# Performance work log

Measured on AMD Instinct MI355X. Metric: run time of the kernel, lower is better.

The kernel has to match this reference:

```python
"""Hybrid decoder trunk: parallel gMLP chunked spatial gating and an RG-LRU recurrence, merged by sigmoid gates, followed by a convolutional gated FFN.

Input  x: (BATCH, SEQ, D_MODEL) float32.
Output  : (BATCH, SEQ, D_MODEL) = final RMSNorm of the residual stream after DEPTH layers.
Each layer:
  h = RMSNorm(x)
  [u | v | x_r | y_r | gA | gB] = h @ W_in            (one combined projection)
  A: y_a = gelu(u) * (tril(W_s) @_chunk LN(gelu(v)) + b_s), with 128-position chunks and 8 head groups
  B: y_b = RG-LRU(causal_conv4(x_r)) * gelu(y_r), with 16 block-diagonal heads
  x += (sigmoid(gA) * (y_a @ P_A) + sigmoid(gB) * (y_b @ P_B)) @ W_out
  x += W_down(gelu(c_g) * c_v), where [c_g | c_v] = causal_conv3(RMSNorm(x) @ W_up)
"""
import jax, jax.numpy as jnp
from jax import lax

D_MODEL = 4096
BATCH = 4
SEQ = 2048
DEPTH = 1

SG_WIDTH = 2048
SG_GROUPS = 8
SG_GROUP_DIM = SG_WIDTH // SG_GROUPS
CHUNK = 128
LRU_WIDTH = 4096
LRU_HEADS = 16
LRU_HEAD_DIM = LRU_WIDTH // LRU_HEADS
LRU_CONV = 4
LRU_C = 8.0
FFN_WIDTH = 3 * D_MODEL
FFN_CONV = 3
EPS = 1e-6
IN_SPLITS = [SG_WIDTH, 2 * SG_WIDTH, 2 * SG_WIDTH + LRU_WIDTH, 2 * SG_WIDTH + 2 * LRU_WIDTH,
             2 * SG_WIDTH + 2 * LRU_WIDTH + D_MODEL]
IN_COLS = 2 * SG_WIDTH + 2 * LRU_WIDTH + 2 * D_MODEL


def rmsnorm(x, g):
    xf = x.astype(jnp.float32)
    var = jnp.mean(xf * xf, axis=-1, keepdims=True)
    return (xf * lax.rsqrt(var + EPS) * g.astype(jnp.float32)).astype(x.dtype)


def layernorm(x, g, b):
    xf = x.astype(jnp.float32)
    mu = jnp.mean(xf, axis=-1, keepdims=True)
    xc = xf - mu
    var = jnp.mean(xc * xc, axis=-1, keepdims=True)
    return (xc * lax.rsqrt(var + EPS) * g.astype(jnp.float32) + b.astype(jnp.float32)).astype(x.dtype)


def causal_dwconv(x, w, b):
    K = w.shape[0]
    S = x.shape[1]
    xp = jnp.pad(x, ((0, 0), (K - 1, 0), (0, 0)))
    w = w.astype(x.dtype)
    out = xp[:, 0:S] * w[0]
    for k in range(1, K):
        out = out + xp[:, k:k + S] * w[k]
    return out + b.astype(x.dtype)


def spatial_gating(u, v, ln_g, ln_b, w_s, b_s):
    B, S, _ = u.shape
    vn = layernorm(v, ln_g, ln_b).reshape(B, S // CHUNK, CHUNK, SG_GROUPS, SG_GROUP_DIM)
    mask = jnp.tril(jnp.ones((CHUNK, CHUNK), dtype=bool))
    w = jnp.where(mask, w_s, 0.0).astype(vn.dtype)
    mixed = jnp.einsum('gts,bcsgd->bctgd', w, vn) + b_s.T.astype(vn.dtype)[:, :, None]
    return u * mixed.reshape(B, S, SG_WIDTH)


def rg_lru(x, w_a, b_a, w_x, b_x, lam):
    B, S, W = x.shape
    xf = x.astype(jnp.float32)
    xh = xf.reshape(B, S, LRU_HEADS, LRU_HEAD_DIM)
    rec_gate = jax.nn.sigmoid(jnp.einsum('bshi,hij->bshj', xh, w_a.astype(jnp.float32)).reshape(B, S, W)
                              + b_a.astype(jnp.float32))
    in_gate = jax.nn.sigmoid(jnp.einsum('bshi,hij->bshj', xh, w_x.astype(jnp.float32)).reshape(B, S, W)
                             + b_x.astype(jnp.float32))
    log_a = -LRU_C * rec_gate * jax.nn.softplus(-lam.astype(jnp.float32))
    a = jnp.exp(log_a)
    gated_x = jnp.sqrt(-jnp.expm1(2.0 * log_a)) * (in_gate * xf)

    def combine(left, right):
        a1, b1 = left
        a2, b2 = right
        return a1 * a2, a2 * b1 + b2

    _, h = lax.associative_scan(combine, (a, gated_x), axis=1)
    return h.astype(x.dtype)


def hybrid_layer(x, g_mix, w_in, sg_ln_g, sg_ln_b, sg_w, sg_b, lru_conv_w, lru_conv_b,
                 lru_wa, lru_ba, lru_wx, lru_bx, lru_lam, p_sg, p_lru, w_out,
                 g_ffn, w_up, ffn_conv_w, ffn_conv_b, w_down):
    h = rmsnorm(x, g_mix)
    proj = h @ w_in.astype(h.dtype)
    z_u, z_v, x_r, y_r, gate_a, gate_b = jnp.split(proj, IN_SPLITS, axis=-1)
    y_a = spatial_gating(jax.nn.gelu(z_u), jax.nn.gelu(z_v), sg_ln_g, sg_ln_b, sg_w, sg_b)
    x_r = causal_dwconv(x_r, lru_conv_w, lru_conv_b)
    y_b = rg_lru(x_r, lru_wa, lru_ba, lru_wx, lru_bx, lru_lam) * jax.nn.gelu(y_r)
    merged = (jax.nn.sigmoid(gate_a) * (y_a @ p_sg.astype(y_a.dtype))
              + jax.nn.sigmoid(gate_b) * (y_b @ p_lru.astype(y_b.dtype)))
    x = x + merged @ w_out.astype(merged.dtype)
    h = rmsnorm(x, g_ffn)
    up = causal_dwconv(h @ w_up.astype(h.dtype), ffn_conv_w, ffn_conv_b)
    c_gate, c_val = jnp.split(up, 2, axis=-1)
    x = x + (jax.nn.gelu(c_gate) * c_val) @ w_down.astype(up.dtype)
    return x


def setup_inputs(seed: int = 0) -> dict:
    key = jax.random.key(seed)
    ks = jax.random.split(key, 24)
    f32 = jnp.float32
    L = DEPTH

    def nrm(k, shape, scale):
        return jax.random.normal(k, shape, f32) * scale

    a0 = jax.random.uniform(ks[14], (L, LRU_WIDTH), f32, 0.9, 0.999)
    p = a0 ** (1.0 / LRU_C)
    lru_lam = jnp.log(p) - jnp.log1p(-p)
    return {
        "x": nrm(ks[0], (BATCH, SEQ, D_MODEL), 1.0),
        "g_mix": 1.0 + nrm(ks[1], (L, D_MODEL), 0.02),
        "w_in": nrm(ks[2], (L, D_MODEL, IN_COLS), D_MODEL ** -0.5),
        "sg_ln_g": 1.0 + nrm(ks[3], (L, SG_WIDTH), 0.02),
        "sg_ln_b": nrm(ks[4], (L, SG_WIDTH), 0.02),
        "sg_w": nrm(ks[5], (L, SG_GROUPS, CHUNK, CHUNK), CHUNK ** -0.5),
        "sg_b": 1.0 + nrm(ks[6], (L, SG_GROUPS, CHUNK), 0.02),
        "lru_conv_w": nrm(ks[7], (L, LRU_CONV, LRU_WIDTH), LRU_CONV ** -0.5),
        "lru_conv_b": nrm(ks[8], (L, LRU_WIDTH), 0.02),
        "lru_wa": nrm(ks[9], (L, LRU_HEADS, LRU_HEAD_DIM, LRU_HEAD_DIM), LRU_HEAD_DIM ** -0.5),
        "lru_ba": nrm(ks[10], (L, LRU_WIDTH), 0.02),
        "lru_wx": nrm(ks[11], (L, LRU_HEADS, LRU_HEAD_DIM, LRU_HEAD_DIM), LRU_HEAD_DIM ** -0.5),
        "lru_bx": nrm(ks[12], (L, LRU_WIDTH), 0.02),
        "lru_lam": lru_lam,
        "p_sg": nrm(ks[15], (L, SG_WIDTH, D_MODEL), SG_WIDTH ** -0.5),
        "p_lru": nrm(ks[16], (L, LRU_WIDTH, D_MODEL), LRU_WIDTH ** -0.5),
        "w_out": nrm(ks[17], (L, D_MODEL, D_MODEL), D_MODEL ** -0.5),
        "g_ffn": 1.0 + nrm(ks[18], (L, D_MODEL), 0.02),
        "w_up": nrm(ks[19], (L, D_MODEL, 2 * FFN_WIDTH), D_MODEL ** -0.5),
        "ffn_conv_w": nrm(ks[20], (L, FFN_CONV, 2 * FFN_WIDTH), FFN_CONV ** -0.5),
        "ffn_conv_b": nrm(ks[21], (L, 2 * FFN_WIDTH), 0.02),
        "w_down": nrm(ks[22], (L, FFN_WIDTH, D_MODEL), FFN_WIDTH ** -0.5),
        "g_final": 1.0 + nrm(ks[23], (D_MODEL,), 0.02),
    }


def reference(x, g_mix, w_in, sg_ln_g, sg_ln_b, sg_w, sg_b, lru_conv_w, lru_conv_b,
              lru_wa, lru_ba, lru_wx, lru_bx, lru_lam, p_sg, p_lru, w_out,
              g_ffn, w_up, ffn_conv_w, ffn_conv_b, w_down, g_final):
    for l in range(DEPTH):
        x = hybrid_layer(x, g_mix[l], w_in[l], sg_ln_g[l], sg_ln_b[l], sg_w[l], sg_b[l],
                         lru_conv_w[l], lru_conv_b[l], lru_wa[l], lru_ba[l], lru_wx[l], lru_bx[l],
                         lru_lam[l], p_sg[l], p_lru[l], w_out[l], g_ffn[l], w_up[l],
                         ffn_conv_w[l], ffn_conv_b[l], w_down[l])
    return rmsnorm(x, g_final)
```

## Files before the change

kernel.hip:

```cpp
#include <hip/hip_runtime.h>
#include <cstdio>
#include <cstdint>

#ifndef MK_N_LAUNCHES
#define MK_N_LAUNCHES 1
#endif

namespace pg8 {
#define PG8_LAS __attribute__((address_space(3)))
typedef unsigned short bf16_t;
typedef short bf16x8 __attribute__((ext_vector_type(8)));
typedef float f32x4 __attribute__((ext_vector_type(4)));
typedef unsigned u32x4 __attribute__((ext_vector_type(4)));
typedef unsigned u32x2 __attribute__((ext_vector_type(2)));
constexpr int BM = 256, BK = 64, HALF = 128, HTB = HALF * BK * 2  , STAGE_BYTES = 8 * HTB, NXCD = 8, WGM = 8;

__host__ __device__ __forceinline__ int lds_byte(int r, int c) { const int st = (r >> 4) * 2 + (c >> 5), rr = r & 15, cc = c & 31, ob = rr * 64 + cc * 2; return st * 1024 + (ob ^ (((ob >> 9) & 1) << 5)); }
__host__ __device__ __forceinline__ void stage_rc(int b, int& R, int& C) { const int st = b / 1024, sb = b % 1024, swz = sb ^ (((sb >> 9) & 1) << 5); R = (st >> 1) * 16 + swz / 64; C = (st & 1) * 32 + (swz % 64) / 2; }
__host__ __device__ __forceinline__ int perm32(int rho) { const int n = rho >> 4, i = rho & 15; return 8 * (i >> 2) + 4 * n + (i & 3); }

struct Unit { int pm, pn; };
struct Gemm { const bf16_t* A; const bf16_t* Bt; int M, N, K; };

struct StaticOrder {
    int nM, nN, nwg, G, c;
    __host__ __device__ void init(int M, int N, int G_, int c_) { nM = M / BM; nN = N / BM; nwg = nM * nN; G = G_; c = c_; }
    __host__ __device__ bool next(int i, Unit& u) const {
        const long L = (long)i * G + c; if (L >= nwg) return false;
        int wgid = (int)L; { const int q = nwg / NXCD, r = nwg % NXCD, xcd = wgid % NXCD, off = wgid / NXCD; wgid = (xcd < r ? xcd * (q + 1) : r * (q + 1) + (xcd - r) * q) + off; }
        const int nig = WGM * nN, gid = wgid / nig, fm = gid * WGM, gsz = (nM - fm) < WGM ? (nM - fm) : WGM;
        u.pm = fm + ((wgid % nig) % gsz); u.pn = (wgid % nig) / gsz; return true;
    }
    __device__ __forceinline__ void a_ready(const Unit&) const {}
    __device__ __forceinline__ void done(const Unit&) const {}
};

__device__ __forceinline__ unsigned cvt_pk_bf16(float lo, float hi) { unsigned r; asm volatile("v_cvt_pk_bf16_f32 %0, %1, %2" : "=v"(r) : "v"(lo), "v"(hi)); return r; }
__device__ __forceinline__ float bf_lo(unsigned w) { return __uint_as_float(w << 16); }
__device__ __forceinline__ float bf_hi(unsigned w) { return __uint_as_float(w & 0xffff0000u); }
__device__ __forceinline__ float sigmoid_f(float z) { return __builtin_amdgcn_rcpf(1.0f + __builtin_amdgcn_exp2f(-1.4426950409f * z)); }
__device__ __forceinline__ float gelu_tanh_f(float v) { const float z = 1.5957691216f * (v + 0.044715f * v * v * v); return v * sigmoid_f(z); }


struct EpiProj {
    static constexpr bool PERM = true, AFTER_DRAIN = false;
    bf16_t *GU, *GV, *XR, *GYR, *SGA, *SGB; float *vsum, *vsq;
    __device__ __forceinline__ void operator()(const f32x4 (&acc)[2][2][4][2], const Unit& u, int wr, int wc, int fr, int fq) const {
        const int pn = u.pn; bf16_t* base; int ldc, colt, act;
        if (pn < 8)       { base = GU;  ldc = 2048; colt = pn * 256;        act = 1; }
        else if (pn < 16) { base = GV;  ldc = 2048; colt = (pn - 8) * 256;  act = 1; }
        else if (pn < 32) { base = XR;  ldc = 4096; colt = (pn - 16) * 256; act = 0; }
        else if (pn < 48) { base = GYR; ldc = 4096; colt = (pn - 32) * 256; act = 1; }
        else if (pn < 64) { base = SGA; ldc = 4096; colt = (pn - 48) * 256; act = 2; }
        else              { base = SGB; ldc = 4096; colt = (pn - 64) * 256; act = 2; }
        const bool st = (pn >= 8) && (pn < 16);
        const int row0 = u.pm * BM + wr * 64 + fr, col0 = colt + wc * 32 + 8 * fq;
#pragma unroll
        for (int ai = 0; ai < 2; ++ai)
#pragma unroll
            for (int m = 0; m < 4; ++m) { const int row = row0 + ai * HALF + m * 16; bf16_t* rowp = base + (size_t)row * ldc + col0; float s = 0.f, q = 0.f;
#pragma unroll
                for (int bj = 0; bj < 2; ++bj) { f32x4 v0 = acc[ai][bj][m][0], v1 = acc[ai][bj][m][1];
                    if (act == 1) {
#pragma unroll
                        for (int j = 0; j < 4; ++j) { v0[j] = gelu_tanh_f(v0[j]); v1[j] = gelu_tanh_f(v1[j]); } }
                    else if (act == 2) {
#pragma unroll
                        for (int j = 0; j < 4; ++j) { v0[j] = sigmoid_f(v0[j]); v1[j] = sigmoid_f(v1[j]); } }
                    if (st) {
#pragma unroll
                        for (int j = 0; j < 4; ++j) { s += v0[j] + v1[j]; q += v0[j] * v0[j] + v1[j] * v1[j]; } }
                    u32x4 w; w.x = cvt_pk_bf16(v0[0], v0[1]); w.y = cvt_pk_bf16(v0[2], v0[3]); w.z = cvt_pk_bf16(v1[0], v1[1]); w.w = cvt_pk_bf16(v1[2], v1[3]);
                    *(u32x4*)(rowp + bj * HALF) = w; }
                if (st) { s += __shfl_xor(s, 16); s += __shfl_xor(s, 32); q += __shfl_xor(q, 16); q += __shfl_xor(q, 32);
                    if (fq == 0) { unsafeAtomicAdd(vsum + row, s); unsafeAtomicAdd(vsq + row, q); } } }
    }
};
struct EpiPA {
    static constexpr bool PERM = true, AFTER_DRAIN = false;
    const bf16_t* SG; float* M1;
    __device__ __forceinline__ void operator()(const f32x4 (&acc)[2][2][4][2], const Unit& u, int wr, int wc, int fr, int fq) const {
        const int row0 = u.pm * BM + wr * 64 + fr, col0 = u.pn * BM + wc * 32 + 8 * fq;
#pragma unroll
        for (int ai = 0; ai < 2; ++ai)
#pragma unroll
            for (int m = 0; m < 4; ++m) { const size_t off = (size_t)(row0 + ai * HALF + m * 16) * 4096 + col0;
#pragma unroll
                for (int bj = 0; bj < 2; ++bj) { const u32x4 g = *(const u32x4*)(SG + off + bj * HALF); const f32x4 a0 = acc[ai][bj][m][0], a1 = acc[ai][bj][m][1];
                    f32x4 o0, o1; o0[0] = a0[0] * bf_lo(g.x); o0[1] = a0[1] * bf_hi(g.x); o0[2] = a0[2] * bf_lo(g.y); o0[3] = a0[3] * bf_hi(g.y);
                    o1[0] = a1[0] * bf_lo(g.z); o1[1] = a1[1] * bf_hi(g.z); o1[2] = a1[2] * bf_lo(g.w); o1[3] = a1[3] * bf_hi(g.w);
                    *(f32x4*)(M1 + off + bj * HALF) = o0; *(f32x4*)(M1 + off + bj * HALF + 4) = o1; } }
    }
};
struct EpiPB {
    static constexpr bool PERM = true, AFTER_DRAIN = false;
    const bf16_t* SG; const float* M1; bf16_t* O;
    __device__ __forceinline__ void operator()(const f32x4 (&acc)[2][2][4][2], const Unit& u, int wr, int wc, int fr, int fq) const {
        const int row0 = u.pm * BM + wr * 64 + fr, col0 = u.pn * BM + wc * 32 + 8 * fq;
#pragma unroll
        for (int ai = 0; ai < 2; ++ai)
#pragma unroll
            for (int m = 0; m < 4; ++m) { const size_t off = (size_t)(row0 + ai * HALF + m * 16) * 4096 + col0;
#pragma unroll
                for (int bj = 0; bj < 2; ++bj) { const u32x4 g = *(const u32x4*)(SG + off + bj * HALF); const f32x4 a0 = acc[ai][bj][m][0], a1 = acc[ai][bj][m][1];
                    const f32x4 p0 = *(const f32x4*)(M1 + off + bj * HALF), p1 = *(const f32x4*)(M1 + off + bj * HALF + 4);
                    u32x4 w; w.x = cvt_pk_bf16(p0[0] + a0[0] * bf_lo(g.x), p0[1] + a0[1] * bf_hi(g.x)); w.y = cvt_pk_bf16(p0[2] + a0[2] * bf_lo(g.y), p0[3] + a0[3] * bf_hi(g.y));
                    w.z = cvt_pk_bf16(p1[0] + a1[0] * bf_lo(g.z), p1[1] + a1[1] * bf_hi(g.z)); w.w = cvt_pk_bf16(p1[2] + a1[2] * bf_lo(g.w), p1[3] + a1[3] * bf_hi(g.w));
                    *(u32x4*)(O + off + bj * HALF) = w; } }
    }
};
template <bool WITH_B> struct EpiResid {
    static constexpr bool PERM = true, AFTER_DRAIN = false;
    const float* XI; float* XO; bf16_t* XB; const float* gain; float* rowss;
    __device__ __forceinline__ void operator()(const f32x4 (&acc)[2][2][4][2], const Unit& u, int wr, int wc, int fr, int fq) const {
        const int row0 = u.pm * BM + wr * 64 + fr, col0 = u.pn * BM + wc * 32 + 8 * fq;
        f32x4 gv[2][2];
        if (WITH_B) {
#pragma unroll
            for (int bj = 0; bj < 2; ++bj) { gv[bj][0] = *(const f32x4*)(gain + col0 + bj * HALF); gv[bj][1] = *(const f32x4*)(gain + col0 + bj * HALF + 4); } }
#pragma unroll
        for (int ai = 0; ai < 2; ++ai)
#pragma unroll
            for (int m = 0; m < 4; ++m) { const int row = row0 + ai * HALF + m * 16; const size_t off = (size_t)row * 4096 + col0; float q = 0.f;
#pragma unroll
                for (int bj = 0; bj < 2; ++bj) { const f32x4 x0 = *(const f32x4*)(XI + off + bj * HALF) + acc[ai][bj][m][0], x1 = *(const f32x4*)(XI + off + bj * HALF + 4) + acc[ai][bj][m][1];
                    *(f32x4*)(XO + off + bj * HALF) = x0; *(f32x4*)(XO + off + bj * HALF + 4) = x1;
#pragma unroll
                    for (int j = 0; j < 4; ++j) q += x0[j] * x0[j] + x1[j] * x1[j];
                    if (WITH_B) { const f32x4 y0 = x0 * gv[bj][0], y1 = x1 * gv[bj][1]; u32x4 w; w.x = cvt_pk_bf16(y0[0], y0[1]); w.y = cvt_pk_bf16(y0[2], y0[3]); w.z = cvt_pk_bf16(y1[0], y1[1]); w.w = cvt_pk_bf16(y1[2], y1[3]);
                        *(u32x4*)(XB + off + bj * HALF) = w; } }
                q += __shfl_xor(q, 16); q += __shfl_xor(q, 32);
                if (fq == 0) unsafeAtomicAdd(rowss + row, q); }
    }
};
struct EpiUp {
    static constexpr bool PERM = true, AFTER_DRAIN = false;
    bf16_t* UP; const float* rowss;
    __device__ __forceinline__ void operator()(const f32x4 (&acc)[2][2][4][2], const Unit& u, int wr, int wc, int fr, int fq) const {
        const int row0 = u.pm * BM + wr * 64 + fr, col0 = u.pn * BM + wc * 32 + 8 * fq;
#pragma unroll
        for (int ai = 0; ai < 2; ++ai)
#pragma unroll
            for (int m = 0; m < 4; ++m) { const int row = row0 + ai * HALF + m * 16; const float rs = 1.0f / sqrtf(rowss[row] * (1.0f / 4096.0f) + 1e-6f); bf16_t* rowp = UP + (size_t)row * 24576 + col0;
#pragma unroll
                for (int bj = 0; bj < 2; ++bj) { const f32x4 v0 = acc[ai][bj][m][0] * rs, v1 = acc[ai][bj][m][1] * rs;
                    u32x4 w; w.x = cvt_pk_bf16(v0[0], v0[1]); w.y = cvt_pk_bf16(v0[2], v0[3]); w.z = cvt_pk_bf16(v1[0], v1[1]); w.w = cvt_pk_bf16(v1[2], v1[3]);
                    *(u32x4*)(rowp + bj * HALF) = w; } }
    }
};

template <class Epi, class Sched, bool ALIGN_EPI = false, bool SP2 = false>
__device__ __forceinline__ void gemm_phase(PG8_LAS unsigned char* lds, const Gemm g, const Sched& S, const Epi& E) {
    int tid = threadIdx.x; asm volatile("" : "+v"(tid));
    const int wid = __builtin_amdgcn_readfirstlane(tid >> 6), lane = tid & 63, wr = wid >> 2, wc = wid & 3, fr = lane & 15, fq = lane >> 4;
    const int K = g.K, nt = K / BK;
    unsigned voffA[2], voffB[2];
#pragma unroll
    for (int i = 0; i < 2; ++i) { int R, C; stage_rc(tid * 16 + i * 8192, R, C); const int Rb = Epi::PERM ? ((R & ~31) + perm32(R & 31)) : R;
        voffA[i] = (unsigned)(R * K + C) * 2u; voffB[i] = (unsigned)(Rb * K + C) * 2u; }
    const size_t kstep = (size_t)(BK * 2);
    const size_t hstep = (size_t)HALF * K * 2;
    const size_t tstep = 2 * hstep;
    const unsigned ldsw = (unsigned)wid * 1024u;
    const int aoff = lds_byte(wr * 64 + fr, fq * 8), boff = lds_byte(wc * 32 + fr, fq * 8);
#define PG8_SA(b, h) (((b) * 2 + (h)) * HTB)
#define PG8_SB(b, h) ((4 + (b) * 2 + (h)) * HTB)
#define PG8_STAGE(bufoff, gbase, voff) do { _Pragma("unroll") for (int _i = 0; _i < 2; ++_i) \
        __builtin_amdgcn_global_load_lds((const unsigned*)((const char*)(gbase) + (voff)[_i]), (PG8_LAS unsigned*)(lds + (bufoff) + ldsw + _i * 8192), 16, 0, 0); } while (0)
#define PG8_LDA(dst, b, h) do { _Pragma("unroll") for (int m = 0; m < 4; ++m) _Pragma("unroll") for (int k = 0; k < 2; ++k) dst[m][k] = *(const PG8_LAS bf16x8*)(lds + PG8_SA(b, h) + aoff + m * 2048 + k * 1024); } while (0)
#define PG8_LDB(dst, b, h) do { _Pragma("unroll") for (int n = 0; n < 2; ++n) _Pragma("unroll") for (int k = 0; k < 2; ++k) dst[n][k] = *(const PG8_LAS bf16x8*)(lds + PG8_SB(b, h) + boff + n * 2048 + k * 1024); } while (0)
#define PG8_MMA(ai, bj, At, Bt) do { __builtin_amdgcn_s_setprio(1); _Pragma("unroll") for (int m = 0; m < 4; ++m) _Pragma("unroll") for (int n = 0; n < 2; ++n) _Pragma("unroll") for (int k = 0; k < 2; ++k) \
        acc[ai][bj][m][n] = __builtin_amdgcn_mfma_f32_16x16x32_bf16(Bt[n][k], At[m][k], acc[ai][bj][m][n], 0, 0, 0); __builtin_amdgcn_s_setprio(0); } while (0)
#define PG8_WAIT_V(n) asm volatile("s_waitcnt vmcnt(" #n ")" ::: "memory")
#define PG8_WAIT_L(n) asm volatile("s_waitcnt lgkmcnt(" #n ")" ::: "memory")
#define PG8_BAR __builtin_amdgcn_s_barrier()
#define PG8_SCHED __builtin_amdgcn_sched_barrier(0)
    Unit cur, nxt; int ui = 0;
    if (!S.next(0, cur)) return;
    f32x4 acc[2][2][4][2];
#pragma unroll
    for (int a = 0; a < 2; ++a)
#pragma unroll
        for (int b = 0; b < 2; ++b)
#pragma unroll
            for (int m = 0; m < 4; ++m)
#pragma unroll
                for (int n = 0; n < 2; ++n) acc[a][b][m][n] = (f32x4){0.f, 0.f, 0.f, 0.f};
    bf16x8 At[4][2], B0[2][2], B1[2][2];
    const char* cA = (const char*)g.A + (size_t)cur.pm * tstep; const char* cB = (const char*)g.Bt + (size_t)cur.pn * tstep;
    S.a_ready(cur);
    if constexpr (SP2) {
        PG8_STAGE(PG8_SB(0, 0), cB, voffB); PG8_STAGE(PG8_SB(0, 1), cB + hstep, voffB); PG8_STAGE(PG8_SA(0, 0), cA, voffA); PG8_STAGE(PG8_SA(0, 1), cA + hstep, voffA);
        if (wr == 1) PG8_BAR;
        PG8_WAIT_V(2); PG8_BAR;
        PG8_STAGE(PG8_SB(1, 0), cB + kstep, voffB); PG8_STAGE(PG8_SA(1, 0), cA + kstep, voffA); PG8_STAGE(PG8_SB(1, 1), cB + hstep + kstep, voffB);
        PG8_WAIT_V(6); PG8_BAR;
    } else {
        PG8_STAGE(PG8_SB(0, 0), cB, voffB); PG8_STAGE(PG8_SA(0, 0), cA, voffA); PG8_STAGE(PG8_SB(0, 1), cB + hstep, voffB); PG8_STAGE(PG8_SA(0, 1), cA + hstep, voffA);
        if (wr == 1) PG8_BAR;
        PG8_WAIT_V(4); PG8_BAR;
        PG8_STAGE(PG8_SB(1, 0), cB + kstep, voffB); PG8_STAGE(PG8_SA(1, 0), cA + kstep, voffA); PG8_STAGE(PG8_SB(1, 1), cB + hstep + kstep, voffB);
        PG8_WAIT_V(6); PG8_BAR;
    }
    for (;;) {
        const bool has_next = S.next(ui + 1, nxt);
        const char* nA = has_next ? (const char*)g.A + (size_t)nxt.pm * tstep : cA; const char* nB = has_next ? (const char*)g.Bt + (size_t)nxt.pn * tstep : cB;
        for (int t = 0; t < nt; t += 2) {
            const bool last = (t == nt - 2);
            const char* a1 = cA + (size_t)(t + 1) * kstep;
            const char* a2 = last ? nA : cA + (size_t)(t + 2) * kstep; const char* b2 = last ? nB : cB + (size_t)(t + 2) * kstep;
            const char* a3 = a2 + kstep; const char* b3 = b2 + kstep;
            if (last && has_next) S.a_ready(nxt);
            if constexpr (SP2) {
            PG8_LDB(B0, 0, 0); PG8_LDB(B1, 0, 1); PG8_SCHED; PG8_LDA(At, 0, 0); PG8_STAGE(PG8_SA(1, 1), a1 + hstep, voffA);
            PG8_WAIT_V(8); PG8_WAIT_L(0); PG8_BAR; PG8_MMA(0, 0, At, B0); PG8_MMA(0, 1, At, B1); PG8_BAR; PG8_SCHED;
            PG8_LDA(At, 0, 1); PG8_STAGE(PG8_SB(0, 0), b2, voffB); PG8_STAGE(PG8_SB(0, 1), b2 + hstep, voffB); PG8_STAGE(PG8_SA(0, 0), a2, voffA);
            PG8_WAIT_V(8); PG8_WAIT_L(0); PG8_BAR; PG8_MMA(1, 0, At, B0); PG8_MMA(1, 1, At, B1); PG8_BAR; PG8_SCHED;
            PG8_LDB(B0, 1, 0); PG8_LDB(B1, 1, 1); PG8_SCHED; PG8_LDA(At, 1, 0); PG8_STAGE(PG8_SA(0, 1), a2 + hstep, voffA);
            PG8_WAIT_V(8); PG8_WAIT_L(0); PG8_BAR; PG8_MMA(0, 0, At, B0); PG8_MMA(0, 1, At, B1); PG8_BAR; PG8_SCHED;
            PG8_LDA(At, 1, 1); PG8_STAGE(PG8_SB(1, 0), b3, voffB); PG8_STAGE(PG8_SB(1, 1), b3 + hstep, voffB); PG8_STAGE(PG8_SA(1, 0), a3, voffA);
            PG8_WAIT_V(8); PG8_WAIT_L(0); PG8_BAR; PG8_MMA(1, 0, At, B0); PG8_MMA(1, 1, At, B1); PG8_BAR; PG8_SCHED;
            } else {
            PG8_LDB(B0, 0, 0); PG8_SCHED; PG8_LDA(At, 0, 0); PG8_STAGE(PG8_SA(1, 1), a1 + hstep, voffA);
            PG8_WAIT_L(8); PG8_BAR; PG8_WAIT_L(0); PG8_MMA(0, 0, At, B0); PG8_BAR; PG8_SCHED;
            PG8_LDB(B1, 0, 1); PG8_STAGE(PG8_SB(0, 0), b2, voffB);
            PG8_BAR; PG8_WAIT_L(0); PG8_MMA(0, 1, At, B1); PG8_BAR;
            PG8_LDA(At, 0, 1); PG8_STAGE(PG8_SA(0, 0), a2, voffA);
            PG8_BAR; PG8_WAIT_L(0); PG8_MMA(1, 0, At, B0); PG8_BAR; PG8_SCHED;
            PG8_STAGE(PG8_SB(0, 1), b2 + hstep, voffB);
            PG8_WAIT_V(6); PG8_BAR; PG8_MMA(1, 1, At, B1); PG8_BAR;
            PG8_LDB(B0, 1, 0); PG8_SCHED; PG8_LDA(At, 1, 0); PG8_STAGE(PG8_SA(0, 1), a2 + hstep, voffA);
            PG8_WAIT_L(8); PG8_BAR; PG8_WAIT_L(0); PG8_MMA(0, 0, At, B0); PG8_BAR; PG8_SCHED;
            PG8_LDB(B1, 1, 1); PG8_STAGE(PG8_SB(1, 0), b3, voffB);
            PG8_BAR; PG8_WAIT_L(0); PG8_MMA(0, 1, At, B1); PG8_BAR;
            PG8_LDA(At, 1, 1); PG8_STAGE(PG8_SA(1, 0), a3, voffA);
            PG8_BAR; PG8_WAIT_L(0); PG8_MMA(1, 0, At, B0); PG8_BAR; PG8_SCHED;
            PG8_STAGE(PG8_SB(1, 1), b3 + hstep, voffB);
            PG8_WAIT_V(6); PG8_BAR; PG8_MMA(1, 1, At, B1); PG8_BAR;
            }
        }
        if constexpr (ALIGN_EPI) { if (wr == 0) PG8_BAR; }
        E(acc, cur, wr, wc, fr, fq); S.done(cur);
        if (!has_next) break;
#pragma unroll
        for (int a = 0; a < 2; ++a)
#pragma unroll
            for (int b = 0; b < 2; ++b)
#pragma unroll
                for (int m = 0; m < 4; ++m)
#pragma unroll
                    for (int n = 0; n < 2; ++n) acc[a][b][m][n] = (f32x4){0.f, 0.f, 0.f, 0.f};
        cur = nxt; cA = nA; cB = nB; ++ui;
        if constexpr (ALIGN_EPI) { if (wr == 1) PG8_BAR; }
    }
    PG8_WAIT_V(0);
    if constexpr (!ALIGN_EPI) { if (wr == 0) PG8_BAR; }
    PG8_BAR;
#undef PG8_SA
#undef PG8_SB
#undef PG8_STAGE
#undef PG8_LDA
#undef PG8_LDB
#undef PG8_MMA
#undef PG8_WAIT_V
#undef PG8_WAIT_L
#undef PG8_BAR
#undef PG8_SCHED
}
}

#ifndef PG8_SP2
#define PG8_SP2 true
#endif
#ifndef PG8_ALIGN
#define PG8_ALIGN true
#endif

constexpr int NWAVES = 8;
constexpr int N_LAUNCHES = MK_N_LAUNCHES;
constexpr int NPH = 9;
constexpr int DM = 4096, SEQ = 2048, NB = 4, M = NB * SEQ;
constexpr int SGW = 2048, SGD = 256, CHUNK = 128;
constexpr int LW = 4096, LH = 16, LHD = 256;
constexpr int FFW = 12288, UPN = 2 * FFW, INC = 20480;
constexpr float EPS = 1e-6f;

constexpr size_t MiB = 1u << 20;
constexpr size_t WS_CTL = 0, CTL_ZERO_BYTES = 1 * MiB;
constexpr size_t WS_WIN = 2 * MiB, WS_WUP = 162 * MiB, WS_WDN = 354 * MiB, WS_PA = 450 * MiB, WS_PB = 466 * MiB, WS_WOUT = 498 * MiB, WS_WA = 530 * MiB, WS_WX = 532 * MiB;
constexpr size_t WS_H = 536 * MiB, WS_GU = 600 * MiB, WS_GV = 632 * MiB, WS_XR = 664 * MiB, WS_GYR = 728 * MiB, WS_SGA = 792 * MiB, WS_SGB = 856 * MiB;
constexpr size_t WS_YA = 920 * MiB, WS_YB = 952 * MiB, WS_M1 = 1016 * MiB, WS_MRG = 1144 * MiB, WS_X1 = 1208 * MiB, WS_X1B = 1336 * MiB, WS_END = 1400 * MiB;
constexpr size_t WS_UP = 536 * MiB;
constexpr size_t WS_G = 920 * MiB;
static_assert(WS_UP + (size_t)M * UPN * 2 <= WS_YA && WS_G + (size_t)M * FFW * 2 <= WS_MRG, "overlay map");
constexpr int CW_TMO = 0;
constexpr int CW_BAR = 4096;
constexpr int CW_VSUM = 16384, CW_VSQ = CW_VSUM + M, CW_RSS2 = CW_VSQ + M, CW_RSS3 = CW_RSS2 + M;
static_assert((CW_RSS3 + M) * 4 <= (int)CTL_ZERO_BYTES, "CTL words inside the memset region");

constexpr int LDS_BYTES = 155648;
constexpr int MISC_OFF = 154624;

#define LAS __attribute__((address_space(3)))
typedef unsigned short bf16;
typedef float f32x4 __attribute__((ext_vector_type(4)));
typedef unsigned u32x4 __attribute__((ext_vector_type(4)));
typedef unsigned u32x2 __attribute__((ext_vector_type(2)));
typedef short bf16x8 __attribute__((ext_vector_type(8)));
#define LDS_WAIT() asm volatile("s_waitcnt lgkmcnt(0)" ::: "memory")
#define VM_WAIT() asm volatile("s_waitcnt vmcnt(0)" ::: "memory")
using pg8::cvt_pk_bf16; using pg8::bf_lo; using pg8::bf_hi; using pg8::sigmoid_f; using pg8::gelu_tanh_f;

#define XB_TMO      128
#define XB_XCNT(j)  (256  + 64 * (j))
#define XB_XSUB(j)  (1280 + 64 * (j))
#define XB_XGEN(j)  (2304 + 64 * (j))
#define XB_TOP      3328
#define XB_TOPGEN   3392
#define XCD_BAR_WORDS 3456
#define XB_SPIN_CAP (1u << 18)
__device__ __forceinline__ unsigned xb_ld(unsigned* p)              { return __hip_atomic_load(p, __ATOMIC_RELAXED, __HIP_MEMORY_SCOPE_AGENT); }
__device__ __forceinline__ unsigned xb_add(unsigned* p, unsigned v) { return __hip_atomic_fetch_add(p, v, __ATOMIC_RELAXED, __HIP_MEMORY_SCOPE_AGENT); }
__device__ __forceinline__ unsigned xb_xcc_id() { return (unsigned)__builtin_amdgcn_s_getreg((3 << 11) | 20) & 0xFu; }
#define XB_SPIN(cond, bar) do { unsigned _sp = 0; while (cond) { __builtin_amdgcn_s_sleep(1); \
    if ((++_sp & 255u) == 0u) { if (xb_ld(&(bar)[XB_TMO])) break; if (_sp > XB_SPIN_CAP) { atomicAdd(&(bar)[XB_TMO], 1u); break; } } } } while (0)
struct XcdBarrier { unsigned* bar; unsigned x; volatile LAS unsigned* st; };
__device__ __forceinline__ XcdBarrier xcd_barrier_post(unsigned* bar, volatile LAS unsigned* st) {
    XcdBarrier b; b.bar = bar; b.x = xb_xcc_id(); b.st = st;
    if (threadIdx.x == 0) (void)xb_add(&bar[XB_XCNT(b.x)], 1u);
    return b;
}
__device__ __forceinline__ void xcd_barrier_complete(unsigned* bar, unsigned x, unsigned& nloc, unsigned& nx) {
    const unsigned G = gridDim.x * gridDim.y * gridDim.z;
    unsigned sum, cnt, mine, sp = 0u;
    for (;;) {
        sum = 0u; cnt = 0u; mine = 0u;
#pragma unroll
        for (unsigned j = 0; j < 16; ++j) { const unsigned c = xb_ld(&bar[XB_XCNT(j)]); sum += c; cnt += (c > 0u) ? 1u : 0u; mine = (j == x) ? c : mine; }
        if (sum == G) break;
        __builtin_amdgcn_s_sleep(1);
        if ((++sp & 255u) == 0u) { if (xb_ld(&bar[XB_TMO])) break; if (sp > XB_SPIN_CAP) { atomicAdd(&bar[XB_TMO], 1u); break; } }
    }
    nloc = mine > 0u ? mine : 1u; nx = cnt > 0u ? cnt : 1u;
}
__device__ __forceinline__ void xcd_barrier(const XcdBarrier& b) {
    asm volatile("s_waitcnt vmcnt(0)" ::: "memory");
    __syncthreads();
    if (threadIdx.x == 0) {
        unsigned* bar = b.bar;
        __builtin_amdgcn_s_waitcnt(0);
        unsigned nloc = b.st[0], nx = b.st[1];
        if (nloc == 0u) { xcd_barrier_complete(bar, b.x, nloc, nx); b.st[0] = nloc; b.st[1] = nx; }
        const unsigned old = xb_add(&bar[XB_XSUB(b.x)], 1u);
        const unsigned gen = old / nloc;
        if (old + 1u == (gen + 1u) * nloc) {
            __builtin_amdgcn_fence(__ATOMIC_RELEASE, "agent");
            asm volatile("s_waitcnt vmcnt(0)" ::: "memory");
            const unsigned og = xb_add(&bar[XB_TOP], 1u);
            const unsigned tg = og / nx;
            if (og + 1u == (tg + 1u) * nx) xb_add(&bar[XB_TOPGEN], 1u);
            else XB_SPIN(xb_ld(&bar[XB_TOPGEN]) == tg, bar);
            __builtin_amdgcn_fence(__ATOMIC_ACQUIRE, "agent");
            xb_add(&bar[XB_XGEN(b.x)], 1u);
            asm volatile("s_waitcnt vmcnt(0)" ::: "memory");
        } else {
            XB_SPIN(xb_ld(&bar[XB_XGEN(b.x)]) == gen, bar);
            __builtin_amdgcn_fence(__ATOMIC_ACQUIRE, "agent");
            asm volatile("s_waitcnt vmcnt(0)" ::: "memory");
        }
    }
    __syncthreads();
}

__device__ __forceinline__ int opaque_tid() { int t = threadIdx.x; asm volatile("" : "+v"(t)); return t; }
__device__ __forceinline__ float wave_sum(float v) {
#pragma unroll
    for (int o = 1; o < 64; o <<= 1) v += __shfl_xor(v, o);
    return v;
}
__device__ __forceinline__ void tr_tile(const float* __restrict__ W, int ldw, bf16* __restrict__ WT, int ldt, int k0, int n0, LAS unsigned* scr, int lane) {
    const int nl = (lane & 15) * 4, kq = lane >> 4;
    f32x4 v[16];
#pragma unroll
    for (int i = 0; i < 8; ++i)
#pragma unroll
        for (int h = 0; h < 2; ++h) v[2 * i + h] = *(const f32x4*)(W + (size_t)(k0 + 8 * i + 2 * kq + h) * ldw + n0 + nl);
#pragma unroll
    for (int i = 0; i < 8; ++i)
#pragma unroll
        for (int j = 0; j < 4; ++j) scr[(nl + j) * 33 + 4 * i + kq] = cvt_pk_bf16(v[2 * i][j], v[2 * i + 1][j]);
    LDS_WAIT(); asm volatile("" ::: "memory");
    const int c = lane & 7, nr = lane >> 3;
#pragma unroll
    for (int it = 0; it < 8; ++it) { const int n = 8 * it + nr; const LAS unsigned* s = scr + n * 33 + 4 * c;
        u32x4 o; o.x = s[0]; o.y = s[1]; o.z = s[2]; o.w = s[3];
        *(u32x4*)(WT + (size_t)(n0 + n) * ldt + k0 + 8 * c) = o; }
    LDS_WAIT(); asm volatile("" ::: "memory");
}

struct Args { const float* in[23]; float* out; unsigned char* ws; int ph_lo, ph_hi; };

__device__ __forceinline__ void p0_prologue(const Args& a, LAS unsigned char* lds, int vcu, int G) {
    const int tid = opaque_tid(), lane = tid & 63, wave = __builtin_amdgcn_readfirstlane(tid >> 6);
    unsigned char* ws = a.ws;
    LAS unsigned* scr = (LAS unsigned*)(lds + wave * 8448);
    const int gw = vcu * NWAVES + wave, NGW = G * NWAVES;
    constexpr int T_IN = (DM / 64) * (INC / 64), T_UP = (DM / 64) * (UPN / 64), T_DN = (FFW / 64) * (DM / 64), T_PA = (SGW / 64) * (DM / 64), T_PB = (LW / 64) * (DM / 64), T_WO = (DM / 64) * (DM / 64), T_G = LH * 16;
    constexpr int NT = T_IN + T_UP + T_DN + T_PA + T_PB + T_WO + 2 * T_G;
    for (int it = gw; it < NT; it += NGW) {
        int r = it;
        if (r < T_IN) { const int nb = INC / 64; tr_tile(a.in[2], INC, (bf16*)(ws + WS_WIN), DM, 64 * (r / nb), 64 * (r % nb), scr, lane); continue; } r -= T_IN;
        if (r < T_UP) { const int nb = UPN / 64; tr_tile(a.in[18], UPN, (bf16*)(ws + WS_WUP), DM, 64 * (r / nb), 64 * (r % nb), scr, lane); continue; } r -= T_UP;
        if (r < T_DN) { const int nb = DM / 64; tr_tile(a.in[21], DM, (bf16*)(ws + WS_WDN), FFW, 64 * (r / nb), 64 * (r % nb), scr, lane); continue; } r -= T_DN;
        if (r < T_PA) { const int nb = DM / 64; tr_tile(a.in[14], DM, (bf16*)(ws + WS_PA), SGW, 64 * (r / nb), 64 * (r % nb), scr, lane); continue; } r -= T_PA;
        if (r < T_PB) { const int nb = DM / 64; tr_tile(a.in[15], DM, (bf16*)(ws + WS_PB), LW, 64 * (r / nb), 64 * (r % nb), scr, lane); continue; } r -= T_PB;
        if (r < T_WO) { const int nb = DM / 64; tr_tile(a.in[16], DM, (bf16*)(ws + WS_WOUT), DM, 64 * (r / nb), 64 * (r % nb), scr, lane); continue; } r -= T_WO;
        if (r < T_G) { const int hd = r >> 4, t = r & 15; tr_tile(a.in[9] + (size_t)hd * LHD * LHD, LHD, (bf16*)(ws + WS_WA) + (size_t)hd * LHD * LHD, LHD, 64 * (t >> 2), 64 * (t & 3), scr, lane); continue; } r -= T_G;
        { const int hd = r >> 4, t = r & 15; tr_tile(a.in[11] + (size_t)hd * LHD * LHD, LHD, (bf16*)(ws + WS_WX) + (size_t)hd * LHD * LHD, LHD, 64 * (t >> 2), 64 * (t & 3), scr, lane); }
    }
    const float* x = a.in[0]; const f32x4* gm = (const f32x4*)a.in[1] + lane; bf16* H = (bf16*)(ws + WS_H);
    for (int m = gw; m < M; m += NGW) {
        const f32x4* xr = (const f32x4*)(x + (size_t)m * DM) + lane; f32x4 v[16]; float s = 0.f;
#pragma unroll
        for (int j = 0; j < 16; ++j) { v[j] = xr[64 * j]; s += (v[j][0] * v[j][0] + v[j][1] * v[j][1]) + (v[j][2] * v[j][2] + v[j][3] * v[j][3]); }
        const float rs = 1.0f / sqrtf(wave_sum(s) * (1.0f / DM) + EPS);
        u32x2* o = (u32x2*)(H + (size_t)m * DM) + lane;
#pragma unroll
        for (int j = 0; j < 16; ++j) { const f32x4 g = gm[64 * j]; u32x2 w; w.x = cvt_pk_bf16(v[j][0] * rs * g[0], v[j][1] * rs * g[1]); w.y = cvt_pk_bf16(v[j][2] * rs * g[2], v[j][3] * rs * g[3]); o[64 * j] = w; }
    }
}

constexpr int MA_PITCH = 272;
constexpr int MA_WT = 0, MA_VN = 128 * MA_PITCH;
__device__ __forceinline__ void mixer_a_unit(const Args& a, LAS unsigned char* lds, int unit) {
    const int tid = opaque_tid(), lane = tid & 63, wave = __builtin_amdgcn_readfirstlane(tid >> 6);
    unsigned char* ws = a.ws;
    const int g = unit & 7, bc = unit >> 3;
    const int R0 = bc * CHUNK, C0 = g * SGD;
    const bf16* GU = (const bf16*)(ws + WS_GU); const bf16* GV = (const bf16*)(ws + WS_GV); bf16* YA = (bf16*)(ws + WS_YA);
    const float* vsum = (const float*)(ws + WS_CTL) + CW_VSUM; const float* vsq = (const float*)(ws + WS_CTL) + CW_VSQ;
    { const int t = tid >> 2, sq = tid & 3; const float* src = a.in[5] + ((size_t)g * CHUNK + t) * CHUNK + 32 * sq;
#pragma unroll
      for (int i = 0; i < 4; ++i) { const f32x4 w0 = *(const f32x4*)(src + 8 * i), w1 = *(const f32x4*)(src + 8 * i + 4); const int s0 = 32 * sq + 8 * i;
          float e[8] = {w0[0], w0[1], w0[2], w0[3], w1[0], w1[1], w1[2], w1[3]};
#pragma unroll
          for (int j = 0; j < 8; ++j) e[j] = (s0 + j <= t) ? e[j] : 0.f;
          u32x4 o; o.x = cvt_pk_bf16(e[0], e[1]); o.y = cvt_pk_bf16(e[2], e[3]); o.z = cvt_pk_bf16(e[4], e[5]); o.w = cvt_pk_bf16(e[6], e[7]);
          *(LAS u32x4*)(lds + MA_WT + t * MA_PITCH + s0 * 2) = o; } }
    { const int s0 = 2 * lane; const int r0 = R0 + s0;
      const float mu0 = vsum[r0] * (1.0f / SGW), mu1 = vsum[r0 + 1] * (1.0f / SGW);
      const float rs0 = 1.0f / sqrtf(fmaxf(vsq[r0] * (1.0f / SGW) - mu0 * mu0, 0.f) + EPS), rs1 = 1.0f / sqrtf(fmaxf(vsq[r0 + 1] * (1.0f / SGW) - mu1 * mu1, 0.f) + EPS);
#pragma unroll
      for (int it = 0; it < 4; ++it) { const int cg = wave * 4 + it; const int col = C0 + 8 * cg;
          const u32x4 q0 = *(const u32x4*)(GV + (size_t)r0 * SGW + col), q1 = *(const u32x4*)(GV + (size_t)(r0 + 1) * SGW + col);
          const f32x4 lg0 = *(const f32x4*)(a.in[3] + col), lg1 = *(const f32x4*)(a.in[3] + col + 4), lb0 = *(const f32x4*)(a.in[4] + col), lb1 = *(const f32x4*)(a.in[4] + col + 4);
          const float x0[8] = {bf_lo(q0.x), bf_hi(q0.x), bf_lo(q0.y), bf_hi(q0.y), bf_lo(q0.z), bf_hi(q0.z), bf_lo(q0.w), bf_hi(q0.w)};
          const float x1[8] = {bf_lo(q1.x), bf_hi(q1.x), bf_lo(q1.y), bf_hi(q1.y), bf_lo(q1.z), bf_hi(q1.z), bf_lo(q1.w), bf_hi(q1.w)};
          const float lg[8] = {lg0[0], lg0[1], lg0[2], lg0[3], lg1[0], lg1[1], lg1[2], lg1[3]}, lb[8] = {lb0[0], lb0[1], lb0[2], lb0[3], lb1[0], lb1[1], lb1[2], lb1[3]};
#pragma unroll
          for (int j = 0; j < 8; ++j) { const float n0 = (x0[j] - mu0) * rs0 * lg[j] + lb[j], n1 = (x1[j] - mu1) * rs1 * lg[j] + lb[j];
              *(LAS unsigned*)(lds + MA_VN + (8 * cg + j) * MA_PITCH + 4 * lane) = cvt_pk_bf16(n0, n1); } } }
    LDS_WAIT(); __syncthreads();
    const int fr = lane & 15, fq = lane >> 4;
    f32x4 acc[8][2];
#pragma unroll
    for (int m = 0; m < 8; ++m) { acc[m][0] = (f32x4){0.f, 0.f, 0.f, 0.f}; acc[m][1] = (f32x4){0.f, 0.f, 0.f, 0.f}; }
#pragma unroll
    for (int ks = 0; ks < 4; ++ks) {
        bf16x8 vf[2];
#pragma unroll
        for (int n = 0; n < 2; ++n) vf[n] = *(const LAS bf16x8*)(lds + MA_VN + (32 * wave + 16 * n + fr) * MA_PITCH + (32 * ks + 8 * fq) * 2);
#pragma unroll
        for (int m = 0; m < 8; ++m) { if (32 * ks > 16 * m + 15) continue;
            const bf16x8 wf = *(const LAS bf16x8*)(lds + MA_WT + (16 * m + fr) * MA_PITCH + (32 * ks + 8 * fq) * 2);
#pragma unroll
            for (int n = 0; n < 2; ++n) acc[m][n] = __builtin_amdgcn_mfma_f32_16x16x32_bf16(vf[n], wf, acc[m][n], 0, 0, 0); }
    }
#pragma unroll
    for (int m = 0; m < 8; ++m) { const int t = 16 * m + fr; const float bs = a.in[6][g * CHUNK + t];
#pragma unroll
        for (int n = 0; n < 2; ++n) { const size_t off = (size_t)(R0 + t) * SGW + C0 + 32 * wave + 16 * n + 4 * fq; const u32x2 gu = *(const u32x2*)(GU + off);
            u32x2 o; o.x = cvt_pk_bf16(bf_lo(gu.x) * (acc[m][n][0] + bs), bf_hi(gu.x) * (acc[m][n][1] + bs)); o.y = cvt_pk_bf16(bf_lo(gu.y) * (acc[m][n][2] + bs), bf_hi(gu.y) * (acc[m][n][3] + bs));
            *(u32x2*)(YA + off) = o; } }
    __syncthreads();
}

constexpr int MB_XPITCH = 528;
constexpr int MB_XC = 0, MB_A = 128 * MB_XPITCH  , MB_G = MB_A + 128 * 65 * 4  , MB_SEG = MB_G + 128 * 65 * 4  , MB_CARRY = MB_SEG + 4096  , MB_CTAB = MB_CARRY + 256  ;
static_assert(MB_CTAB + 5 * 256 * 4 <= MISC_OFF, "mixer B LDS map");
__device__ __forceinline__ void mixer_b_unit(const Args& a, LAS unsigned char* lds, int unit) {
    const int tid = opaque_tid(), lane = tid & 63, wave = __builtin_amdgcn_readfirstlane(tid >> 6);
    unsigned char* ws = a.ws;
    const int q = unit & 3, hd = (unit >> 2) & 15, b = unit >> 6;
    const int HC = hd * LHD, OC = HC + 64 * q;
    const bf16* XR = (const bf16*)(ws + WS_XR); const bf16* GYR = (const bf16*)(ws + WS_GYR); bf16* YB = (bf16*)(ws + WS_YB);
    const bf16* WaT = (const bf16*)(ws + WS_WA) + (size_t)hd * LHD * LHD; const bf16* WxT = (const bf16*)(ws + WS_WX) + (size_t)hd * LHD * LHD;
    const int fr = lane & 15, fq = lane >> 4, cb = wave & 3, rh = wave >> 2;
    bf16x8 bfa[8], bfx[8];
#pragma unroll
    for (int ks = 0; ks < 8; ++ks) { const size_t o = (size_t)(64 * q + 16 * cb + fr) * LHD + 32 * ks + 8 * fq; bfa[ks] = *(const bf16x8*)(WaT + o); bfx[ks] = *(const bf16x8*)(WxT + o); }
    float ba[4], bx[4], sp[4];
#pragma unroll
    for (int e = 0; e < 4; ++e) { const int col = OC + 16 * cb + 4 * fq + e; ba[e] = a.in[10][col]; bx[e] = a.in[12][col]; sp[e] = log1pf(expf(-a.in[13][col])); }
    const int cg = tid & 31, rg = tid >> 5;
    LAS float* ctab = (LAS float*)(lds + MB_CTAB);
    for (int i = tid; i < 5 * LHD; i += NWAVES * 64) { const int k = i >> 8, c = i & 255; ctab[i] = (k < 4) ? a.in[7][(size_t)k * LW + HC + c] : a.in[8][HC + c]; }
    LAS float* abuf = (LAS float*)(lds + MB_A); LAS float* gbuf = (LAS float*)(lds + MB_G);
    LAS float* segP = (LAS float*)(lds + MB_SEG); LAS float* segH = segP + 512; LAS float* carry = (LAS float*)(lds + MB_CARRY);
    if (tid < 64) carry[tid] = 0.f;
    LDS_WAIT(); __syncthreads();
    for (int step = 0; step < SEQ / 128; ++step) {
        const int t0 = step * 128; const size_t rowbase = (size_t)b * SEQ + t0;
        { const int r0 = 8 * rg; u32x4 raw[11];
#pragma unroll
          for (int i = 0; i < 11; ++i) { const int tt = t0 + r0 - 3 + i; raw[i] = (tt >= 0) ? *(const u32x4*)(XR + ((size_t)b * SEQ + tt) * LW + HC + 8 * cg) : (u32x4){0u, 0u, 0u, 0u}; }
          f32x4 cw[5][2];
#pragma unroll
          for (int k = 0; k < 5; ++k) { cw[k][0] = *(const LAS f32x4*)(ctab + k * LHD + 8 * cg); cw[k][1] = *(const LAS f32x4*)(ctab + k * LHD + 8 * cg + 4); }
#pragma unroll
          for (int r = 0; r < 8; ++r) { float o[8];
#pragma unroll
              for (int j = 0; j < 8; ++j) o[j] = cw[4][j >> 2][j & 3];
#pragma unroll
              for (int k = 0; k < 4; ++k) { const u32x4 w = raw[r + k];
                  o[0] += cw[k][0][0] * bf_lo(w.x); o[1] += cw[k][0][1] * bf_hi(w.x); o[2] += cw[k][0][2] * bf_lo(w.y); o[3] += cw[k][0][3] * bf_hi(w.y);
                  o[4] += cw[k][1][0] * bf_lo(w.z); o[5] += cw[k][1][1] * bf_hi(w.z); o[6] += cw[k][1][2] * bf_lo(w.w); o[7] += cw[k][1][3] * bf_hi(w.w); }
              u32x4 p; p.x = cvt_pk_bf16(o[0], o[1]); p.y = cvt_pk_bf16(o[2], o[3]); p.z = cvt_pk_bf16(o[4], o[5]); p.w = cvt_pk_bf16(o[6], o[7]);
              *(LAS u32x4*)(lds + MB_XC + (r0 + r) * MB_XPITCH + 16 * cg) = p; } }
        LDS_WAIT(); __syncthreads();
        f32x4 ca[4], cx[4];
#pragma unroll
        for (int m = 0; m < 4; ++m) { ca[m] = (f32x4){0.f, 0.f, 0.f, 0.f}; cx[m] = (f32x4){0.f, 0.f, 0.f, 0.f}; }
#pragma unroll
        for (int ks = 0; ks < 8; ++ks)
#pragma unroll
            for (int m = 0; m < 4; ++m) { const bf16x8 af = *(const LAS bf16x8*)(lds + MB_XC + (64 * rh + 16 * m + fr) * MB_XPITCH + (32 * ks + 8 * fq) * 2);
                ca[m] = __builtin_amdgcn_mfma_f32_16x16x32_bf16(bfa[ks], af, ca[m], 0, 0, 0); cx[m] = __builtin_amdgcn_mfma_f32_16x16x32_bf16(bfx[ks], af, cx[m], 0, 0, 0); }
#pragma unroll
        for (int m = 0; m < 4; ++m) { const int r = 64 * rh + 16 * m + fr; const int cl = 16 * cb + 4 * fq;
            const u32x2 xw = *(const LAS u32x2*)(lds + MB_XC + r * MB_XPITCH + (64 * q + cl) * 2);
            const float xv[4] = {bf_lo(xw.x), bf_hi(xw.x), bf_lo(xw.y), bf_hi(xw.y)};
#pragma unroll
            for (int e = 0; e < 4; ++e) { const float rg_ = sigmoid_f(ca[m][e] + ba[e]), ig = sigmoid_f(cx[m][e] + bx[e]);
                const float la = -8.0f * rg_ * sp[e]; const float av = __builtin_amdgcn_exp2f(1.4426950409f * la);
                const float y = 2.0f * la;
                const float ser = -y * (1.0f + y * (0.5f + y * (0.16666667f + y * (0.041666668f + y * (0.0083333338f + y * 0.0013888889f)))));
                const float om = (y > -0.25f) ? ser : (1.0f - av * av);
                abuf[r * 65 + cl + e] = av; gbuf[r * 65 + cl + e] = sqrtf(om) * ig * xv[e]; } }
        LDS_WAIT(); __syncthreads();
        { const int col = lane, sg = wave; float P = 1.f, Hh = 0.f; float av[16], gv[16];
#pragma unroll
          for (int i = 0; i < 16; ++i) { av[i] = abuf[(16 * sg + i) * 65 + col]; gv[i] = gbuf[(16 * sg + i) * 65 + col]; }
#pragma unroll
          for (int i = 0; i < 16; ++i) { Hh = av[i] * Hh + gv[i]; P *= av[i]; }
          segP[sg * 64 + col] = P; segH[sg * 64 + col] = Hh;
          LDS_WAIT(); __syncthreads();
          float c = carry[col];
          for (int s = 0; s < sg; ++s) c = segP[s * 64 + col] * c + segH[s * 64 + col];
          const size_t gb = (rowbase + 16 * sg) * LW + OC + col;
          unsigned short yr[16];
#pragma unroll
          for (int i = 0; i < 16; ++i) yr[i] = GYR[gb + (size_t)i * LW];
#pragma unroll
          for (int i = 0; i < 16; ++i) { c = av[i] * c + gv[i]; const float y = c * __uint_as_float((unsigned)yr[i] << 16); YB[gb + (size_t)i * LW] = (bf16)(cvt_pk_bf16(y, 0.f) & 0xffffu); }
          __syncthreads();
          if (sg == 7) carry[col] = c;
        }
        LDS_WAIT(); __syncthreads();
    }
}

__device__ __forceinline__ void p6_convgate(const Args& a, int vcu, int G) {
    const int gt = vcu * (NWAVES * 64) + opaque_tid(), NT = G * NWAVES * 64;
    unsigned char* ws = a.ws; const bf16* UP = (const bf16*)(ws + WS_UP); bf16* Gb = (bf16*)(ws + WS_G);
    constexpr int NCG = FFW / 8, RB = 32, NITEM = NCG * (M / RB);
    const float* cw = a.in[19]; const float* cbv = a.in[20];
    for (int item = gt; item < NITEM; item += NT) {
        const int cg = item % NCG, rb = item / NCG; const int c0 = 8 * cg, row0 = rb * RB; const bool first = (row0 % SEQ) == 0;
        float wg[3][8], wv[3][8], bg[8], bv[8];
#pragma unroll
        for (int k = 0; k < 3; ++k) { const f32x4 g0 = *(const f32x4*)(cw + (size_t)k * UPN + c0), g1 = *(const f32x4*)(cw + (size_t)k * UPN + c0 + 4), v0 = *(const f32x4*)(cw + (size_t)k * UPN + FFW + c0), v1 = *(const f32x4*)(cw + (size_t)k * UPN + FFW + c0 + 4);
#pragma unroll
            for (int j = 0; j < 4; ++j) { wg[k][j] = g0[j]; wg[k][4 + j] = g1[j]; wv[k][j] = v0[j]; wv[k][4 + j] = v1[j]; } }
        { const f32x4 g0 = *(const f32x4*)(cbv + c0), g1 = *(const f32x4*)(cbv + c0 + 4), v0 = *(const f32x4*)(cbv + FFW + c0), v1 = *(const f32x4*)(cbv + FFW + c0 + 4);
#pragma unroll
          for (int j = 0; j < 4; ++j) { bg[j] = g0[j]; bg[4 + j] = g1[j]; bv[j] = v0[j]; bv[4 + j] = v1[j]; } }
        u32x4 g2 = {0u, 0u, 0u, 0u}, g1 = g2, v2 = g2, v1 = g2;
        if (!first) { g2 = *(const u32x4*)(UP + (size_t)(row0 - 2) * UPN + c0); g1 = *(const u32x4*)(UP + (size_t)(row0 - 1) * UPN + c0);
                      v2 = *(const u32x4*)(UP + (size_t)(row0 - 2) * UPN + FFW + c0); v1 = *(const u32x4*)(UP + (size_t)(row0 - 1) * UPN + FFW + c0); }
#pragma unroll 4
        for (int r = 0; r < RB; ++r) { const u32x4 g0 = *(const u32x4*)(UP + (size_t)(row0 + r) * UPN + c0), v0 = *(const u32x4*)(UP + (size_t)(row0 + r) * UPN + FFW + c0);
            const unsigned gw2[4] = {g2.x, g2.y, g2.z, g2.w}, gw1[4] = {g1.x, g1.y, g1.z, g1.w}, gw0[4] = {g0.x, g0.y, g0.z, g0.w}, vw2[4] = {v2.x, v2.y, v2.z, v2.w}, vw1[4] = {v1.x, v1.y, v1.z, v1.w}, vw0[4] = {v0.x, v0.y, v0.z, v0.w};
            float o[8];
#pragma unroll
            for (int p = 0; p < 4; ++p) {
                const float cgl = bg[2 * p] + wg[0][2 * p] * bf_lo(gw2[p]) + wg[1][2 * p] * bf_lo(gw1[p]) + wg[2][2 * p] * bf_lo(gw0[p]);
                const float cgh = bg[2 * p + 1] + wg[0][2 * p + 1] * bf_hi(gw2[p]) + wg[1][2 * p + 1] * bf_hi(gw1[p]) + wg[2][2 * p + 1] * bf_hi(gw0[p]);
                const float cvl = bv[2 * p] + wv[0][2 * p] * bf_lo(vw2[p]) + wv[1][2 * p] * bf_lo(vw1[p]) + wv[2][2 * p] * bf_lo(vw0[p]);
                const float cvh = bv[2 * p + 1] + wv[0][2 * p + 1] * bf_hi(vw2[p]) + wv[1][2 * p + 1] * bf_hi(vw1[p]) + wv[2][2 * p + 1] * bf_hi(vw0[p]);
                o[2 * p] = gelu_tanh_f(cgl) * cvl; o[2 * p + 1] = gelu_tanh_f(cgh) * cvh; }
            u32x4 w; w.x = cvt_pk_bf16(o[0], o[1]); w.y = cvt_pk_bf16(o[2], o[3]); w.z = cvt_pk_bf16(o[4], o[5]); w.w = cvt_pk_bf16(o[6], o[7]);
            *(u32x4*)(Gb + (size_t)(row0 + r) * FFW + c0) = w;
            g2 = g1; g1 = g0; v2 = v1; v1 = v0; }
    }
}

__device__ __forceinline__ void p8_final(const Args& a, int vcu, int G) {
    const int tid = opaque_tid(), lane = tid & 63, gw = vcu * NWAVES + __builtin_amdgcn_readfirstlane(tid >> 6), NGW = G * NWAVES;
    const float* rss = (const float*)(a.ws + WS_CTL) + CW_RSS3; const f32x4* gf = (const f32x4*)a.in[22] + lane;
    for (int m = gw; m < M; m += NGW) { const float rs = 1.0f / sqrtf(rss[m] * (1.0f / DM) + EPS); f32x4* o = (f32x4*)(a.out + (size_t)m * DM) + lane;
#pragma unroll
        for (int j = 0; j < 16; ++j) { const f32x4 v = o[64 * j], g = gf[64 * j]; o[64 * j] = v * rs * g; } }
}

__global__ void __launch_bounds__(NWAVES * 64, 2) hyb_fwd(Args args) {
    extern __shared__ __attribute__((aligned(16))) unsigned char lds_raw[];
    LAS unsigned char* lds = (LAS unsigned char*)lds_raw;
    volatile LAS unsigned* MISC = (volatile LAS unsigned*)(lds + MISC_OFF);
    const int tid = threadIdx.x;
    const int G = gridDim.x; const int bx = blockIdx.x; const int vcu = (G % 8 == 0) ? (bx % 8) * (G / 8) + bx / 8 : bx;
    unsigned char* ws = args.ws;
    unsigned* ctl = (unsigned*)(ws + WS_CTL);
    for (int u = tid; u < (LDS_BYTES - MISC_OFF) / 4; u += NWAVES * 64) ((LAS unsigned*)(lds + MISC_OFF))[u] = 0u;
    __syncthreads();
    XcdBarrier bar; bar.bar = ctl + CW_BAR; bar.x = 0; bar.st = nullptr;
    if (N_LAUNCHES == 1) bar = xcd_barrier_post(ctl + CW_BAR, MISC + 8);
#define GRID_BAR() do { if (N_LAUNCHES == 1) xcd_barrier(bar); } while (0)
    const int lo = args.ph_lo, hi = args.ph_hi;
#ifndef PH_MASK
#define PH_MASK 0x1ff
#endif
#define IN(k) (((PH_MASK >> (k)) & 1) && lo <= (k) && (k) < hi)
#define BOTH(k) (IN(k) && IN((k) + 1))
    float* fctl = (float*)ctl;

    if (IN(0)) { p0_prologue(args, lds, vcu, G); if (BOTH(0)) GRID_BAR(); }

    if (IN(1)) {
        pg8::Gemm g{(const bf16*)(ws + WS_H), (const bf16*)(ws + WS_WIN), M, INC, DM}; pg8::StaticOrder S; S.init(M, INC, G, bx);
        pg8::EpiProj E{(bf16*)(ws + WS_GU), (bf16*)(ws + WS_GV), (bf16*)(ws + WS_XR), (bf16*)(ws + WS_GYR), (bf16*)(ws + WS_SGA), (bf16*)(ws + WS_SGB), fctl + CW_VSUM, fctl + CW_VSQ};
        pg8::gemm_phase<pg8::EpiProj, pg8::StaticOrder, PG8_ALIGN, PG8_SP2>(lds, g, S, E);
        if (BOTH(1)) GRID_BAR();
    }

    if (IN(2)) {
        for (int u = bx; u < NB * LH * 4; u += G) mixer_b_unit(args, lds, u);
        for (int u = bx; u < NB * (SEQ / CHUNK) * 8; u += G) mixer_a_unit(args, lds, u);
        if (BOTH(2)) GRID_BAR();
    }

    if (IN(3)) {
        { pg8::Gemm g{(const bf16*)(ws + WS_YA), (const bf16*)(ws + WS_PA), M, DM, SGW}; pg8::StaticOrder S; S.init(M, DM, G, bx);
          pg8::EpiPA E{(const bf16*)(ws + WS_SGA), (float*)(ws + WS_M1)};
          pg8::gemm_phase<pg8::EpiPA, pg8::StaticOrder, PG8_ALIGN, PG8_SP2>(lds, g, S, E); }
        { pg8::Gemm g{(const bf16*)(ws + WS_YB), (const bf16*)(ws + WS_PB), M, DM, LW}; pg8::StaticOrder S; S.init(M, DM, G, bx);
          pg8::EpiPB E{(const bf16*)(ws + WS_SGB), (const float*)(ws + WS_M1), (bf16*)(ws + WS_MRG)};
          pg8::gemm_phase<pg8::EpiPB, pg8::StaticOrder, PG8_ALIGN, PG8_SP2>(lds, g, S, E); }
        if (BOTH(3)) GRID_BAR();
    }

    if (IN(4)) {
        pg8::Gemm g{(const bf16*)(ws + WS_MRG), (const bf16*)(ws + WS_WOUT), M, DM, DM}; pg8::StaticOrder S; S.init(M, DM, G, bx);
        pg8::EpiResid<true> E{args.in[0], (float*)(ws + WS_X1), (bf16*)(ws + WS_X1B), args.in[17], fctl + CW_RSS2};
        pg8::gemm_phase<pg8::EpiResid<true>, pg8::StaticOrder, PG8_ALIGN, PG8_SP2>(lds, g, S, E);
        if (BOTH(4)) GRID_BAR();
    }

    if (IN(5)) {
        pg8::Gemm g{(const bf16*)(ws + WS_X1B), (const bf16*)(ws + WS_WUP), M, UPN, DM}; pg8::StaticOrder S; S.init(M, UPN, G, bx);
        pg8::EpiUp E{(bf16*)(ws + WS_UP), fctl + CW_RSS2};
        pg8::gemm_phase<pg8::EpiUp, pg8::StaticOrder, PG8_ALIGN, PG8_SP2>(lds, g, S, E);
        if (BOTH(5)) GRID_BAR();
    }

    if (IN(6)) { p6_convgate(args, vcu, G); if (BOTH(6)) GRID_BAR(); }

    if (IN(7)) {
        pg8::Gemm g{(const bf16*)(ws + WS_G), (const bf16*)(ws + WS_WDN), M, DM, FFW}; pg8::StaticOrder S; S.init(M, DM, G, bx);
        pg8::EpiResid<false> E{(const float*)(ws + WS_X1), args.out, nullptr, nullptr, fctl + CW_RSS3};
        pg8::gemm_phase<pg8::EpiResid<false>, pg8::StaticOrder, PG8_ALIGN, PG8_SP2>(lds, g, S, E);
        if (BOTH(7)) GRID_BAR();
    }

    if (IN(8)) p8_final(args, vcu, G);
#undef IN
#undef BOTH
#undef GRID_BAR
}

extern "C" void kernel_launch(void* const* d_in, const int* in_sizes, int n_in, void* d_out, int out_size, void* d_ws, size_t ws_size, hipStream_t stream) {
    static int grid = 0;
    if (grid == 0) {
        if (n_in != 23 || out_size != M * DM || ws_size < WS_END) { fprintf(stderr, "kernel_launch: unexpected shapes (n_in %d, out %d, ws %zu)\n", n_in, out_size, ws_size); grid = -1; return; }
        int dev = 0, cus = 0, per_cu = 0;
        if (hipGetDevice(&dev) != hipSuccess || hipDeviceGetAttribute(&cus, hipDeviceAttributeMultiprocessorCount, dev) != hipSuccess) { grid = -1; return; }
        if (hipFuncSetAttribute((const void*)hyb_fwd, hipFuncAttributeMaxDynamicSharedMemorySize, LDS_BYTES) != hipSuccess) { fprintf(stderr, "kernel_launch: hipFuncSetAttribute failed\n"); grid = -1; return; }
        if (hipOccupancyMaxActiveBlocksPerMultiprocessor(&per_cu, (const void*)hyb_fwd, NWAVES * 64, LDS_BYTES) != hipSuccess || per_cu < 1) { fprintf(stderr, "kernel_launch: occupancy query says %d\n", per_cu); }
        (void)hipGetLastError();
        grid = cus;
    }
    if (grid < 0) return;
    (void)in_sizes;
    (void)hipMemsetAsync((char*)d_ws + WS_CTL, 0, CTL_ZERO_BYTES, stream);
    Args a{};
    for (int i = 0; i < 23; ++i) a.in[i] = (const float*)d_in[i];
    a.out = (float*)d_out; a.ws = (unsigned char*)d_ws;
    if (N_LAUNCHES == 1) { a.ph_lo = 0; a.ph_hi = NPH; hipLaunchKernelGGL(hyb_fwd, dim3(grid), dim3(NWAVES * 64), LDS_BYTES, stream, a); }
    else for (int p = 0; p < NPH; ++p) { a.ph_lo = p; a.ph_hi = p + 1; hipLaunchKernelGGL(hyb_fwd, dim3(grid), dim3(NWAVES * 64), LDS_BYTES, stream, a); }
}
```

Measured before the change: 4.330 ms.

## Fuse FFN causal conv and gelu gate into up-projection GEMM epilogue

```diff
diff --git a/kernel.hip b/kernel.hip
--- a/kernel.hip
+++ b/kernel.hip
@@ -43,7 +43,7 @@
 
 
 struct EpiProj {
-    static constexpr bool PERM = true, AFTER_DRAIN = false;
+    static constexpr bool PERM = true, AFTER_DRAIN = false, PERMA = false;
     bf16_t *GU, *GV, *XR, *GYR, *SGA, *SGB; float *vsum, *vsq;
     __device__ __forceinline__ void operator()(const f32x4 (&acc)[2][2][4][2], const Unit& u, int wr, int wc, int fr, int fq) const {
         const int pn = u.pn; bf16_t* base; int ldc, colt, act;
@@ -77,7 +77,7 @@
     }
 };
 struct EpiPA {
-    static constexpr bool PERM = true, AFTER_DRAIN = false;
+    static constexpr bool PERM = true, AFTER_DRAIN = false, PERMA = false;
     const bf16_t* SG; float* M1;
     __device__ __forceinline__ void operator()(const f32x4 (&acc)[2][2][4][2], const Unit& u, int wr, int wc, int fr, int fq) const {
         const int row0 = u.pm * BM + wr * 64 + fr, col0 = u.pn * BM + wc * 32 + 8 * fq;
@@ -93,7 +93,7 @@
     }
 };
 struct EpiPB {
-    static constexpr bool PERM = true, AFTER_DRAIN = false;
+    static constexpr bool PERM = true, AFTER_DRAIN = false, PERMA = false;
     const bf16_t* SG; const float* M1; bf16_t* O;
     __device__ __forceinline__ void operator()(const f32x4 (&acc)[2][2][4][2], const Unit& u, int wr, int wc, int fr, int fq) const {
         const int row0 = u.pm * BM + wr * 64 + fr, col0 = u.pn * BM + wc * 32 + 8 * fq;
@@ -110,7 +110,7 @@
     }
 };
 template <bool WITH_B> struct EpiResid {
-    static constexpr bool PERM = true, AFTER_DRAIN = false;
+    static constexpr bool PERM = true, AFTER_DRAIN = false, PERMA = false;
     const float* XI; float* XO; bf16_t* XB; const float* gain; float* rowss;
     __device__ __forceinline__ void operator()(const f32x4 (&acc)[2][2][4][2], const Unit& u, int wr, int wc, int fr, int fq) const {
         const int row0 = u.pm * BM + wr * 64 + fr, col0 = u.pn * BM + wc * 32 + 8 * fq;
@@ -133,19 +133,74 @@
                 if (fq == 0) unsafeAtomicAdd(rowss + row, q); }
     }
 };
-struct EpiUp {
-    static constexpr bool PERM = true, AFTER_DRAIN = false;
-    bf16_t* UP; const float* rowss;
-    __device__ __forceinline__ void operator()(const f32x4 (&acc)[2][2][4][2], const Unit& u, int wr, int wc, int fr, int fq) const {
-        const int row0 = u.pm * BM + wr * 64 + fr, col0 = u.pn * BM + wc * 32 + 8 * fq;
-#pragma unroll
-        for (int ai = 0; ai < 2; ++ai)
-#pragma unroll
-            for (int m = 0; m < 4; ++m) { const int row = row0 + ai * HALF + m * 16; const float rs = 1.0f / sqrtf(rowss[row] * (1.0f / 4096.0f) + 1e-6f); bf16_t* rowp = UP + (size_t)row * 24576 + col0;
-#pragma unroll
-                for (int bj = 0; bj < 2; ++bj) { const f32x4 v0 = acc[ai][bj][m][0] * rs, v1 = acc[ai][bj][m][1] * rs;
-                    u32x4 w; w.x = cvt_pk_bf16(v0[0], v0[1]); w.y = cvt_pk_bf16(v0[2], v0[3]); w.z = cvt_pk_bf16(v1[0], v1[1]); w.w = cvt_pk_bf16(v1[2], v1[3]);
-                    *(u32x4*)(rowp + bj * HALF) = w; } }
+__device__ __forceinline__ float dpp_shr1(float old, float x) { return __int_as_float(__builtin_amdgcn_update_dpp(__float_as_int(old), __float_as_int(x), 0x111, 0xf, 0xf, false)); }
+__device__ __forceinline__ float gelu_mul(float g, float v) {
+    const float t = g * (-2.3022082f + -0.10294324f * g * g);
+    return g * v * __builtin_amdgcn_rcpf(1.0f + __builtin_amdgcn_exp2f(t)); }
+struct EpiUpGate {
+    static constexpr bool PERM = true, AFTER_DRAIN = false, PERMA = true;
+    bf16_t* G; const float* rowss; const float* cw; const float* cb; float* HEAD; float* TAIL; PG8_LAS float* halo;
+    __device__ __forceinline__ void operator()(f32x4 (&acc)[2][2][4][2], const Unit& u, int wr, int wc, int fr, int fq) const {
+        const int row0 = u.pm * BM + wr * 64 + 4 * fr;
+        const int cbase = u.pn * 128 + wc * 32 + 8 * fq;
+        f32x4 wg[3], wv[3], bg, bv;
+#pragma unroll
+        for (int k = 0; k < 3; ++k) { wg[k] = *(const f32x4*)(cw + (size_t)k * 24576 + cbase); wv[k] = *(const f32x4*)(cw + (size_t)k * 24576 + 12288 + cbase); }
+        bg = *(const f32x4*)(cb + cbase); bv = *(const f32x4*)(cb + 12288 + cbase);
+#pragma unroll
+        for (int ai = 0; ai < 2; ++ai) { const f32x4 q = *(const f32x4*)(rowss + row0 + ai * HALF);
+#pragma unroll
+            for (int m = 0; m < 4; ++m) { const float rs = 1.0f / sqrtf(q[m] * (1.0f / 4096.0f) + 1e-6f);
+#pragma unroll
+                for (int bj = 0; bj < 2; ++bj) { acc[ai][bj][m][0] *= rs; acc[ai][bj][m][1] *= rs; } } }
+        const size_t tb = ((size_t)(u.pm * 96 + u.pn) * 2) * 256;
+#pragma unroll
+        for (int ai = 0; ai < 2; ++ai) { const int blk = 2 * ai + wr;
+            if (fr == 15) {
+#pragma unroll
+                for (int bj = 0; bj < 2; ++bj)
+#pragma unroll
+                    for (int n = 0; n < 2; ++n)
+#pragma unroll
+                        for (int mm = 0; mm < 2; ++mm) { const f32x4 v = acc[ai][bj][2 + mm][n];
+#pragma unroll
+                            for (int e = 0; e < 4; ++e) halo[((blk * 4 + wc) * 4 + fq) * 32 + (bj * 8 + n * 4 + e) * 2 + mm] = v[e];
+                            if (blk == 3) *(f32x4*)(TAIL + tb + (size_t)mm * 256 + bj * HALF + wc * 32 + 8 * fq + 4 * n) = v; } }
+            if (blk == 0 && fr == 0) {
+#pragma unroll
+                for (int bj = 0; bj < 2; ++bj)
+#pragma unroll
+                    for (int n = 0; n < 2; ++n)
+#pragma unroll
+                        for (int mm = 0; mm < 2; ++mm) *(f32x4*)(HEAD + tb + (size_t)mm * 256 + bj * HALF + wc * 32 + 8 * fq + 4 * n) = acc[0][bj][mm][n]; } }
+        asm volatile("s_waitcnt lgkmcnt(0)" ::: "memory"); __builtin_amdgcn_s_barrier(); asm volatile("" ::: "memory");
+#pragma unroll
+        for (int n = 0; n < 2; ++n) {
+            if (n == 1) {
+#pragma unroll
+                for (int k = 0; k < 3; ++k) { wg[k] = *(const f32x4*)(cw + (size_t)k * 24576 + cbase + 4); wv[k] = *(const f32x4*)(cw + (size_t)k * 24576 + 12288 + cbase + 4); }
+                bg = *(const f32x4*)(cb + cbase + 4); bv = *(const f32x4*)(cb + 12288 + cbase + 4); }
+#pragma unroll
+            for (int ai = 0; ai < 2; ++ai) { const int blk = 2 * ai + wr; const int pblk = blk > 0 ? blk - 1 : 0; const float hz = blk > 0 ? 1.0f : 0.0f;
+                f32x4 q2[2], q3[2];
+#pragma unroll
+                for (int bj = 0; bj < 2; ++bj) {
+                    const PG8_LAS f32x4* hp = (const PG8_LAS f32x4*)(halo + ((pblk * 4 + wc) * 4 + fq) * 32 + (bj * 8 + n * 4) * 2);
+                    const f32x4 ha = hp[0] * hz, hb = hp[1] * hz;
+                    q2[bj][0] = dpp_shr1(ha[0], acc[ai][bj][2][n][0]); q3[bj][0] = dpp_shr1(ha[1], acc[ai][bj][3][n][0]);
+                    q2[bj][1] = dpp_shr1(ha[2], acc[ai][bj][2][n][1]); q3[bj][1] = dpp_shr1(ha[3], acc[ai][bj][3][n][1]);
+                    q2[bj][2] = dpp_shr1(hb[0], acc[ai][bj][2][n][2]); q3[bj][2] = dpp_shr1(hb[1], acc[ai][bj][3][n][2]);
+                    q2[bj][3] = dpp_shr1(hb[2], acc[ai][bj][2][n][3]); q3[bj][3] = dpp_shr1(hb[3], acc[ai][bj][3][n][3]); }
+#pragma unroll
+                for (int m = 0; m < 4; ++m) { const int row = row0 + ai * HALF + m;
+                    const f32x4 s1g = (m == 0) ? q3[0] : acc[ai][0][m > 0 ? m - 1 : 0][n], s2g = (m == 0) ? q2[0] : (m == 1) ? q3[0] : acc[ai][0][m > 1 ? m - 2 : 0][n];
+                    const f32x4 s1v = (m == 0) ? q3[1] : acc[ai][1][m > 0 ? m - 1 : 0][n], s2v = (m == 0) ? q2[1] : (m == 1) ? q3[1] : acc[ai][1][m > 1 ? m - 2 : 0][n];
+                    const f32x4 cgt = bg + wg[0] * s2g + wg[1] * s1g + wg[2] * acc[ai][0][m][n], cvl = bv + wv[0] * s2v + wv[1] * s1v + wv[2] * acc[ai][1][m][n];
+                    float o[4];
+#pragma unroll
+                    for (int e = 0; e < 4; ++e) o[e] = gelu_mul(cgt[e], cvl[e]);
+                    u32x2 w; w.x = cvt_pk_bf16(o[0], o[1]); w.y = cvt_pk_bf16(o[2], o[3]);
+                    *(u32x2*)(G + (size_t)row * 12288 + cbase + 4 * n) = w; } } }
     }
 };
 
@@ -157,7 +212,8 @@
     unsigned voffA[2], voffB[2];
 #pragma unroll
     for (int i = 0; i < 2; ++i) { int R, C; stage_rc(tid * 16 + i * 8192, R, C); const int Rb = Epi::PERM ? ((R & ~31) + perm32(R & 31)) : R;
-        voffA[i] = (unsigned)(R * K + C) * 2u; voffB[i] = (unsigned)(Rb * K + C) * 2u; }
+        const int Ra = Epi::PERMA ? ((R & 64) + 4 * (R & 15) + ((R >> 4) & 3)) : R;
+        voffA[i] = (unsigned)(Ra * K + C) * 2u; voffB[i] = (unsigned)(Rb * K + C) * 2u; }
     const size_t kstep = (size_t)(BK * 2);
     const size_t hstep = (size_t)HALF * K * 2;
     const size_t tstep = 2 * hstep;
@@ -290,16 +346,17 @@
 constexpr size_t WS_WIN = 2 * MiB, WS_WUP = 162 * MiB, WS_WDN = 354 * MiB, WS_PA = 450 * MiB, WS_PB = 466 * MiB, WS_WOUT = 498 * MiB, WS_WA = 530 * MiB, WS_WX = 532 * MiB;
 constexpr size_t WS_H = 536 * MiB, WS_GU = 600 * MiB, WS_GV = 632 * MiB, WS_XR = 664 * MiB, WS_GYR = 728 * MiB, WS_SGA = 792 * MiB, WS_SGB = 856 * MiB;
 constexpr size_t WS_YA = 920 * MiB, WS_YB = 952 * MiB, WS_M1 = 1016 * MiB, WS_MRG = 1144 * MiB, WS_X1 = 1208 * MiB, WS_X1B = 1336 * MiB, WS_END = 1400 * MiB;
-constexpr size_t WS_UP = 536 * MiB;
+constexpr size_t WS_HEAD = 536 * MiB, WS_TAIL = 544 * MiB;
 constexpr size_t WS_G = 920 * MiB;
-static_assert(WS_UP + (size_t)M * UPN * 2 <= WS_YA && WS_G + (size_t)M * FFW * 2 <= WS_MRG, "overlay map");
+static_assert(WS_TAIL + (size_t)32 * 96 * 2 * 256 * 4 <= WS_GU && WS_G + (size_t)M * FFW * 2 <= WS_MRG, "overlay map");
 constexpr int CW_TMO = 0;
 constexpr int CW_BAR = 4096;
-constexpr int CW_VSUM = 16384, CW_VSQ = CW_VSUM + M, CW_RSS2 = CW_VSQ + M, CW_RSS3 = CW_RSS2 + M;
-static_assert((CW_RSS3 + M) * 4 <= (int)CTL_ZERO_BYTES, "CTL words inside the memset region");
+constexpr int CW_VSUM = 16384, CW_VSQ = CW_VSUM + M, CW_RSS2 = CW_VSQ + M, CW_RSS3 = CW_RSS2 + M, CW_DUMMY = CW_RSS3 + M;
+static_assert((CW_DUMMY + 2 * M) * 4 <= (int)CTL_ZERO_BYTES, "CTL words inside the memset region");
 
 constexpr int LDS_BYTES = 155648;
 constexpr int MISC_OFF = 154624;
+constexpr int HALO_OFF = 131072;
 
 #define LAS __attribute__((address_space(3)))
 typedef unsigned short bf16;
@@ -309,6 +366,7 @@
 typedef short bf16x8 __attribute__((ext_vector_type(8)));
 #define LDS_WAIT() asm volatile("s_waitcnt lgkmcnt(0)" ::: "memory")
 #define VM_WAIT() asm volatile("s_waitcnt vmcnt(0)" ::: "memory")
+#define LDS_BARRIER() do { asm volatile("s_waitcnt lgkmcnt(0)" ::: "memory"); __builtin_amdgcn_s_barrier(); asm volatile("" ::: "memory"); } while (0)
 using pg8::cvt_pk_bf16; using pg8::bf_lo; using pg8::bf_hi; using pg8::sigmoid_f; using pg8::gelu_tanh_f;
 
 #define XB_TMO      128
@@ -378,7 +436,7 @@
     for (int o = 1; o < 64; o <<= 1) v += __shfl_xor(v, o);
     return v;
 }
-__device__ __forceinline__ void tr_tile(const float* __restrict__ W, int ldw, bf16* __restrict__ WT, int ldt, int k0, int n0, LAS unsigned* scr, int lane) {
+__device__ __forceinline__ void tr_tile(const float* __restrict__ W, int ldw, bf16* __restrict__ WT, int ldt, int k0, int n0, int dn0, LAS unsigned* scr, int lane) {
     const int nl = (lane & 15) * 4, kq = lane >> 4;
     f32x4 v[16];
 #pragma unroll
@@ -394,7 +452,7 @@
 #pragma unroll
     for (int it = 0; it < 8; ++it) { const int n = 8 * it + nr; const LAS unsigned* s = scr + n * 33 + 4 * c;
         u32x4 o; o.x = s[0]; o.y = s[1]; o.z = s[2]; o.w = s[3];
-        *(u32x4*)(WT + (size_t)(n0 + n) * ldt + k0 + 8 * c) = o; }
+        *(u32x4*)(WT + (size_t)(dn0 + n) * ldt + k0 + 8 * c) = o; }
     LDS_WAIT(); asm volatile("" ::: "memory");
 }
 
@@ -409,14 +467,15 @@
     constexpr int NT = T_IN + T_UP + T_DN + T_PA + T_PB + T_WO + 2 * T_G;
     for (int it = gw; it < NT; it += NGW) {
         int r = it;
-        if (r < T_IN) { const int nb = INC / 64; tr_tile(a.in[2], INC, (bf16*)(ws + WS_WIN), DM, 64 * (r / nb), 64 * (r % nb), scr, lane); continue; } r -= T_IN;
-        if (r < T_UP) { const int nb = UPN / 64; tr_tile(a.in[18], UPN, (bf16*)(ws + WS_WUP), DM, 64 * (r / nb), 64 * (r % nb), scr, lane); continue; } r -= T_UP;
-        if (r < T_DN) { const int nb = DM / 64; tr_tile(a.in[21], DM, (bf16*)(ws + WS_WDN), FFW, 64 * (r / nb), 64 * (r % nb), scr, lane); continue; } r -= T_DN;
-        if (r < T_PA) { const int nb = DM / 64; tr_tile(a.in[14], DM, (bf16*)(ws + WS_PA), SGW, 64 * (r / nb), 64 * (r % nb), scr, lane); continue; } r -= T_PA;
-        if (r < T_PB) { const int nb = DM / 64; tr_tile(a.in[15], DM, (bf16*)(ws + WS_PB), LW, 64 * (r / nb), 64 * (r % nb), scr, lane); continue; } r -= T_PB;
-        if (r < T_WO) { const int nb = DM / 64; tr_tile(a.in[16], DM, (bf16*)(ws + WS_WOUT), DM, 64 * (r / nb), 64 * (r % nb), scr, lane); continue; } r -= T_WO;
-        if (r < T_G) { const int hd = r >> 4, t = r & 15; tr_tile(a.in[9] + (size_t)hd * LHD * LHD, LHD, (bf16*)(ws + WS_WA) + (size_t)hd * LHD * LHD, LHD, 64 * (t >> 2), 64 * (t & 3), scr, lane); continue; } r -= T_G;
-        { const int hd = r >> 4, t = r & 15; tr_tile(a.in[11] + (size_t)hd * LHD * LHD, LHD, (bf16*)(ws + WS_WX) + (size_t)hd * LHD * LHD, LHD, 64 * (t >> 2), 64 * (t & 3), scr, lane); }
+        if (r < T_IN) { const int nb = INC / 64; tr_tile(a.in[2], INC, (bf16*)(ws + WS_WIN), DM, 64 * (r / nb), 64 * (r % nb), 64 * (r % nb), scr, lane); continue; } r -= T_IN;
+        if (r < T_UP) { const int nb = UPN / 64; const int n0 = 64 * (r % nb); const int ch = (n0 < FFW) ? n0 : n0 - FFW; const int dn0 = (ch >> 7) * 256 + (ch & 127) + ((n0 < FFW) ? 0 : 128);
+          tr_tile(a.in[18], UPN, (bf16*)(ws + WS_WUP), DM, 64 * (r / nb), n0, dn0, scr, lane); continue; } r -= T_UP;
+        if (r < T_DN) { const int nb = DM / 64; tr_tile(a.in[21], DM, (bf16*)(ws + WS_WDN), FFW, 64 * (r / nb), 64 * (r % nb), 64 * (r % nb), scr, lane); continue; } r -= T_DN;
+        if (r < T_PA) { const int nb = DM / 64; tr_tile(a.in[14], DM, (bf16*)(ws + WS_PA), SGW, 64 * (r / nb), 64 * (r % nb), 64 * (r % nb), scr, lane); continue; } r -= T_PA;
+        if (r < T_PB) { const int nb = DM / 64; tr_tile(a.in[15], DM, (bf16*)(ws + WS_PB), LW, 64 * (r / nb), 64 * (r % nb), 64 * (r % nb), scr, lane); continue; } r -= T_PB;
+        if (r < T_WO) { const int nb = DM / 64; tr_tile(a.in[16], DM, (bf16*)(ws + WS_WOUT), DM, 64 * (r / nb), 64 * (r % nb), 64 * (r % nb), scr, lane); continue; } r -= T_WO;
+        if (r < T_G) { const int hd = r >> 4, t = r & 15; tr_tile(a.in[9] + (size_t)hd * LHD * LHD, LHD, (bf16*)(ws + WS_WA) + (size_t)hd * LHD * LHD, LHD, 64 * (t >> 2), 64 * (t & 3), 64 * (t & 3), scr, lane); continue; } r -= T_G;
+        { const int hd = r >> 4, t = r & 15; tr_tile(a.in[11] + (size_t)hd * LHD * LHD, LHD, (bf16*)(ws + WS_WX) + (size_t)hd * LHD * LHD, LHD, 64 * (t >> 2), 64 * (t & 3), 64 * (t & 3), scr, lane); }
     }
     const float* x = a.in[0]; const f32x4* gm = (const f32x4*)a.in[1] + lane; bf16* H = (bf16*)(ws + WS_H);
     for (int m = gw; m < M; m += NGW) {
@@ -486,8 +545,9 @@
 }
 
 constexpr int MB_XPITCH = 528;
-constexpr int MB_XC = 0, MB_A = 128 * MB_XPITCH  , MB_G = MB_A + 128 * 65 * 4  , MB_SEG = MB_G + 128 * 65 * 4  , MB_CARRY = MB_SEG + 4096  , MB_CTAB = MB_CARRY + 256  ;
+constexpr int MB_XC = 0, MB_AG = 128 * MB_XPITCH  , MB_CTAB = MB_AG + 128 * 65 * 8  ;
 static_assert(MB_CTAB + 5 * 256 * 4 <= MISC_OFF, "mixer B LDS map");
+typedef float f32x2 __attribute__((ext_vector_type(2)));
 __device__ __forceinline__ void mixer_b_unit(const Args& a, LAS unsigned char* lds, int unit) {
     const int tid = opaque_tid(), lane = tid & 63, wave = __builtin_amdgcn_readfirstlane(tid >> 6);
     unsigned char* ws = a.ws;
@@ -501,20 +561,21 @@
     for (int ks = 0; ks < 8; ++ks) { const size_t o = (size_t)(64 * q + 16 * cb + fr) * LHD + 32 * ks + 8 * fq; bfa[ks] = *(const bf16x8*)(WaT + o); bfx[ks] = *(const bf16x8*)(WxT + o); }
     float ba[4], bx[4], sp[4];
 #pragma unroll
-    for (int e = 0; e < 4; ++e) { const int col = OC + 16 * cb + 4 * fq + e; ba[e] = a.in[10][col]; bx[e] = a.in[12][col]; sp[e] = log1pf(expf(-a.in[13][col])); }
+    for (int e = 0; e < 4; ++e) { const int col = OC + 16 * cb + 4 * fq + e; ba[e] = a.in[10][col]; bx[e] = a.in[12][col]; sp[e] = -8.0f * log1pf(expf(-a.in[13][col])); }
     const int cg = tid & 31, rg = tid >> 5;
     LAS float* ctab = (LAS float*)(lds + MB_CTAB);
     for (int i = tid; i < 5 * LHD; i += NWAVES * 64) { const int k = i >> 8, c = i & 255; ctab[i] = (k < 4) ? a.in[7][(size_t)k * LW + HC + c] : a.in[8][HC + c]; }
-    LAS float* abuf = (LAS float*)(lds + MB_A); LAS float* gbuf = (LAS float*)(lds + MB_G);
-    LAS float* segP = (LAS float*)(lds + MB_SEG); LAS float* segH = segP + 512; LAS float* carry = (LAS float*)(lds + MB_CARRY);
-    if (tid < 64) carry[tid] = 0.f;
+    LAS f32x2* ag = (LAS f32x2*)(lds + MB_AG);
+    const int c8 = lane & 7, rgp = lane >> 3;
+    float carry = 0.f;
+    const bf16* xrp = XR + ((size_t)b * SEQ + 8 * rg) * LW + HC + 8 * cg;
+    u32x4 raw[11];
+#pragma unroll
+    for (int i = 0; i < 11; ++i) raw[i] = (8 * rg - 3 + i >= 0) ? *(const u32x4*)(xrp + (ptrdiff_t)(i - 3) * LW) : (u32x4){0u, 0u, 0u, 0u};
     LDS_WAIT(); __syncthreads();
     for (int step = 0; step < SEQ / 128; ++step) {
         const int t0 = step * 128; const size_t rowbase = (size_t)b * SEQ + t0;
-        { const int r0 = 8 * rg; u32x4 raw[11];
-#pragma unroll
-          for (int i = 0; i < 11; ++i) { const int tt = t0 + r0 - 3 + i; raw[i] = (tt >= 0) ? *(const u32x4*)(XR + ((size_t)b * SEQ + tt) * LW + HC + 8 * cg) : (u32x4){0u, 0u, 0u, 0u}; }
-          f32x4 cw[5][2];
+        { f32x4 cw[5][2];
 #pragma unroll
           for (int k = 0; k < 5; ++k) { cw[k][0] = *(const LAS f32x4*)(ctab + k * LHD + 8 * cg); cw[k][1] = *(const LAS f32x4*)(ctab + k * LHD + 8 * cg + 4); }
 #pragma unroll
@@ -526,82 +587,64 @@
                   o[0] += cw[k][0][0] * bf_lo(w.x); o[1] += cw[k][0][1] * bf_hi(w.x); o[2] += cw[k][0][2] * bf_lo(w.y); o[3] += cw[k][0][3] * bf_hi(w.y);
                   o[4] += cw[k][1][0] * bf_lo(w.z); o[5] += cw[k][1][1] * bf_hi(w.z); o[6] += cw[k][1][2] * bf_lo(w.w); o[7] += cw[k][1][3] * bf_hi(w.w); }
               u32x4 p; p.x = cvt_pk_bf16(o[0], o[1]); p.y = cvt_pk_bf16(o[2], o[3]); p.z = cvt_pk_bf16(o[4], o[5]); p.w = cvt_pk_bf16(o[6], o[7]);
-              *(LAS u32x4*)(lds + MB_XC + (r0 + r) * MB_XPITCH + 16 * cg) = p; } }
-        LDS_WAIT(); __syncthreads();
-        f32x4 ca[4], cx[4];
-#pragma unroll
-        for (int m = 0; m < 4; ++m) { ca[m] = (f32x4){0.f, 0.f, 0.f, 0.f}; cx[m] = (f32x4){0.f, 0.f, 0.f, 0.f}; }
-#pragma unroll
-        for (int ks = 0; ks < 8; ++ks)
-#pragma unroll
-            for (int m = 0; m < 4; ++m) { const bf16x8 af = *(const LAS bf16x8*)(lds + MB_XC + (64 * rh + 16 * m + fr) * MB_XPITCH + (32 * ks + 8 * fq) * 2);
-                ca[m] = __builtin_amdgcn_mfma_f32_16x16x32_bf16(bfa[ks], af, ca[m], 0, 0, 0); cx[m] = __builtin_amdgcn_mfma_f32_16x16x32_bf16(bfx[ks], af, cx[m], 0, 0, 0); }
-#pragma unroll
-        for (int m = 0; m < 4; ++m) { const int r = 64 * rh + 16 * m + fr; const int cl = 16 * cb + 4 * fq;
-            const u32x2 xw = *(const LAS u32x2*)(lds + MB_XC + r * MB_XPITCH + (64 * q + cl) * 2);
-            const float xv[4] = {bf_lo(xw.x), bf_hi(xw.x), bf_lo(xw.y), bf_hi(xw.y)};
-#pragma unroll
-            for (int e = 0; e < 4; ++e) { const float rg_ = sigmoid_f(ca[m][e] + ba[e]), ig = sigmoid_f(cx[m][e] + bx[e]);
-                const float la = -8.0f * rg_ * sp[e]; const float av = __builtin_amdgcn_exp2f(1.4426950409f * la);
-                const float y = 2.0f * la;
-                const float ser = -y * (1.0f + y * (0.5f + y * (0.16666667f + y * (0.041666668f + y * (0.0083333338f + y * 0.0013888889f)))));
-                const float om = (y > -0.25f) ? ser : (1.0f - av * av);
-                abuf[r * 65 + cl + e] = av; gbuf[r * 65 + cl + e] = sqrtf(om) * ig * xv[e]; } }
-        LDS_WAIT(); __syncthreads();
-        { const int col = lane, sg = wave; float P = 1.f, Hh = 0.f; float av[16], gv[16];
-#pragma unroll
-          for (int i = 0; i < 16; ++i) { av[i] = abuf[(16 * sg + i) * 65 + col]; gv[i] = gbuf[(16 * sg + i) * 65 + col]; }
-#pragma unroll
-          for (int i = 0; i < 16; ++i) { Hh = av[i] * Hh + gv[i]; P *= av[i]; }
-          segP[sg * 64 + col] = P; segH[sg * 64 + col] = Hh;
-          LDS_WAIT(); __syncthreads();
-          float c = carry[col];
-          for (int s = 0; s < sg; ++s) c = segP[s * 64 + col] * c + segH[s * 64 + col];
-          const size_t gb = (rowbase + 16 * sg) * LW + OC + col;
-          unsigned short yr[16];
-#pragma unroll
-          for (int i = 0; i < 16; ++i) yr[i] = GYR[gb + (size_t)i * LW];
-#pragma unroll
-          for (int i = 0; i < 16; ++i) { c = av[i] * c + gv[i]; const float y = c * __uint_as_float((unsigned)yr[i] << 16); YB[gb + (size_t)i * LW] = (bf16)(cvt_pk_bf16(y, 0.f) & 0xffffu); }
-          __syncthreads();
-          if (sg == 7) carry[col] = c;
-        }
-        LDS_WAIT(); __syncthreads();
-    }
-}
-
-__device__ __forceinline__ void p6_convgate(const Args& a, int vcu, int G) {
+              *(LAS u32x4*)(lds + MB_XC + (8 * rg + r) * MB_XPITCH + 16 * cg) = p; } }
+        if (step + 1 < SEQ / 128) {
+#pragma unroll
+            for (int i = 0; i < 11; ++i) raw[i] = *(const u32x4*)(xrp + (ptrdiff_t)(t0 + 128 + i - 3) * LW); }
+        const size_t gb = (rowbase + 16 * rgp) * LW + OC + 8 * wave + c8;
+        unsigned short yr[16];
+#pragma unroll
+        for (int i = 0; i < 16; ++i) yr[i] = GYR[gb + (size_t)i * LW];
+        LDS_BARRIER();
+        { f32x4 ca[4], cx[4];
+#pragma unroll
+          for (int m = 0; m < 4; ++m) { ca[m] = (f32x4){0.f, 0.f, 0.f, 0.f}; cx[m] = (f32x4){0.f, 0.f, 0.f, 0.f}; }
+#pragma unroll
+          for (int ks = 0; ks < 8; ++ks)
+#pragma unroll
+              for (int m = 0; m < 4; ++m) { const bf16x8 af = *(const LAS bf16x8*)(lds + MB_XC + (64 * rh + 16 * m + fr) * MB_XPITCH + (32 * ks + 8 * fq) * 2);
+                  ca[m] = __builtin_amdgcn_mfma_f32_16x16x32_bf16(bfa[ks], af, ca[m], 0, 0, 0); cx[m] = __builtin_amdgcn_mfma_f32_16x16x32_bf16(bfx[ks], af, cx[m], 0, 0, 0); }
+#pragma unroll
+          for (int m = 0; m < 4; ++m) { const int r = 64 * rh + 16 * m + fr; const int cl = 16 * cb + 4 * fq;
+              const u32x2 xw = *(const LAS u32x2*)(lds + MB_XC + r * MB_XPITCH + (64 * q + cl) * 2);
+              const float xv[4] = {bf_lo(xw.x), bf_hi(xw.x), bf_lo(xw.y), bf_hi(xw.y)};
+#pragma unroll
+              for (int e = 0; e < 4; ++e) { const float rgt = sigmoid_f(ca[m][e] + ba[e]), ig = sigmoid_f(cx[m][e] + bx[e]);
+                  const float la = rgt * sp[e]; const float av = __builtin_amdgcn_exp2f(1.4426950409f * la);
+                  const float y = 2.0f * la;
+                  const float om = (y > -0.0625f) ? -y * (1.0f + y * (0.5f + y * (0.16666667f + y * 0.041666668f))) : (1.0f - av * av);
+                  ag[r * 65 + cl + e] = (f32x2){av, __builtin_amdgcn_sqrtf(om) * ig * xv[e]}; } } }
+        LDS_BARRIER();
+        { f32x2 v[16]; float P = 1.f, Hh = 0.f;
+#pragma unroll
+          for (int i = 0; i < 16; ++i) { v[i] = ag[(16 * rgp + i) * 65 + 8 * wave + c8]; Hh = v[i].x * Hh + v[i].y; P *= v[i].x; }
+#pragma unroll
+          for (int d = 8; d < 64; d <<= 1) { const float Pp = __shfl_up(P, d), Hp = __shfl_up(Hh, d); if (lane >= d) { Hh = P * Hp + Hh; P = P * Pp; } }
+          const float Pe = __shfl_up(P, 8), He = __shfl_up(Hh, 8);
+          float c = (rgp == 0) ? carry : (Pe * carry + He);
+          const float Pt = __shfl(P, 56 + c8), Ht = __shfl(Hh, 56 + c8);
+          carry = Pt * carry + Ht;
+#pragma unroll
+          for (int i = 0; i < 16; ++i) { c = v[i].x * c + v[i].y; const float y = c * __uint_as_float((unsigned)yr[i] << 16); YB[gb + (size_t)i * LW] = (bf16)(cvt_pk_bf16(y, 0.f) & 0xffffu); } }
+    }
+    __syncthreads();
+}
+
+__device__ __forceinline__ void p6_fixup(const Args& a, int vcu, int G) {
     const int gt = vcu * (NWAVES * 64) + opaque_tid(), NT = G * NWAVES * 64;
-    unsigned char* ws = a.ws; const bf16* UP = (const bf16*)(ws + WS_UP); bf16* Gb = (bf16*)(ws + WS_G);
-    constexpr int NCG = FFW / 8, RB = 32, NITEM = NCG * (M / RB);
+    unsigned char* ws = a.ws; const float* HEAD = (const float*)(ws + WS_HEAD); const float* TAIL = (const float*)(ws + WS_TAIL); bf16* Gb = (bf16*)(ws + WS_G);
     const float* cw = a.in[19]; const float* cbv = a.in[20];
-    for (int item = gt; item < NITEM; item += NT) {
-        const int cg = item % NCG, rb = item / NCG; const int c0 = 8 * cg, row0 = rb * RB; const bool first = (row0 % SEQ) == 0;
-        float wg[3][8], wv[3][8], bg[8], bv[8];
-#pragma unroll
-        for (int k = 0; k < 3; ++k) { const f32x4 g0 = *(const f32x4*)(cw + (size_t)k * UPN + c0), g1 = *(const f32x4*)(cw + (size_t)k * UPN + c0 + 4), v0 = *(const f32x4*)(cw + (size_t)k * UPN + FFW + c0), v1 = *(const f32x4*)(cw + (size_t)k * UPN + FFW + c0 + 4);
-#pragma unroll
-            for (int j = 0; j < 4; ++j) { wg[k][j] = g0[j]; wg[k][4 + j] = g1[j]; wv[k][j] = v0[j]; wv[k][4 + j] = v1[j]; } }
-        { const f32x4 g0 = *(const f32x4*)(cbv + c0), g1 = *(const f32x4*)(cbv + c0 + 4), v0 = *(const f32x4*)(cbv + FFW + c0), v1 = *(const f32x4*)(cbv + FFW + c0 + 4);
-#pragma unroll
-          for (int j = 0; j < 4; ++j) { bg[j] = g0[j]; bg[4 + j] = g1[j]; bv[j] = v0[j]; bv[4 + j] = v1[j]; } }
-        u32x4 g2 = {0u, 0u, 0u, 0u}, g1 = g2, v2 = g2, v1 = g2;
-        if (!first) { g2 = *(const u32x4*)(UP + (size_t)(row0 - 2) * UPN + c0); g1 = *(const u32x4*)(UP + (size_t)(row0 - 1) * UPN + c0);
-                      v2 = *(const u32x4*)(UP + (size_t)(row0 - 2) * UPN + FFW + c0); v1 = *(const u32x4*)(UP + (size_t)(row0 - 1) * UPN + FFW + c0); }
-#pragma unroll 4
-        for (int r = 0; r < RB; ++r) { const u32x4 g0 = *(const u32x4*)(UP + (size_t)(row0 + r) * UPN + c0), v0 = *(const u32x4*)(UP + (size_t)(row0 + r) * UPN + FFW + c0);
-            const unsigned gw2[4] = {g2.x, g2.y, g2.z, g2.w}, gw1[4] = {g1.x, g1.y, g1.z, g1.w}, gw0[4] = {g0.x, g0.y, g0.z, g0.w}, vw2[4] = {v2.x, v2.y, v2.z, v2.w}, vw1[4] = {v1.x, v1.y, v1.z, v1.w}, vw0[4] = {v0.x, v0.y, v0.z, v0.w};
-            float o[8];
-#pragma unroll
-            for (int p = 0; p < 4; ++p) {
-                const float cgl = bg[2 * p] + wg[0][2 * p] * bf_lo(gw2[p]) + wg[1][2 * p] * bf_lo(gw1[p]) + wg[2][2 * p] * bf_lo(gw0[p]);
-                const float cgh = bg[2 * p + 1] + wg[0][2 * p + 1] * bf_hi(gw2[p]) + wg[1][2 * p + 1] * bf_hi(gw1[p]) + wg[2][2 * p + 1] * bf_hi(gw0[p]);
-                const float cvl = bv[2 * p] + wv[0][2 * p] * bf_lo(vw2[p]) + wv[1][2 * p] * bf_lo(vw1[p]) + wv[2][2 * p] * bf_lo(vw0[p]);
-                const float cvh = bv[2 * p + 1] + wv[0][2 * p + 1] * bf_hi(vw2[p]) + wv[1][2 * p + 1] * bf_hi(vw1[p]) + wv[2][2 * p + 1] * bf_hi(vw0[p]);
-                o[2 * p] = gelu_tanh_f(cgl) * cvl; o[2 * p + 1] = gelu_tanh_f(cgh) * cvh; }
-            u32x4 w; w.x = cvt_pk_bf16(o[0], o[1]); w.y = cvt_pk_bf16(o[2], o[3]); w.z = cvt_pk_bf16(o[4], o[5]); w.w = cvt_pk_bf16(o[6], o[7]);
-            *(u32x4*)(Gb + (size_t)(row0 + r) * FFW + c0) = w;
-            g2 = g1; g1 = g0; v2 = v1; v1 = v0; }
+    for (int item = gt; item < 32 * 96 * 128; item += NT) {
+        const int jj = item & 127, t = item >> 7, pn = t % 96, pm = t / 96; const int c = 128 * pn + jj;
+        const float* hb = HEAD + ((size_t)(pm * 96 + pn) * 2) * 256;
+        const float h0g = hb[jj], h1g = hb[256 + jj], h0v = hb[128 + jj], h1v = hb[256 + 128 + jj];
+        float t0g = 0.f, t1g = 0.f, t0v = 0.f, t1v = 0.f;
+        if (pm & 7) { const float* tb = TAIL + ((size_t)((pm - 1) * 96 + pn) * 2) * 256; t0g = tb[jj]; t1g = tb[256 + jj]; t0v = tb[128 + jj]; t1v = tb[256 + 128 + jj]; }
+        const float wg0 = cw[c], wg1 = cw[UPN + c], wg2 = cw[2 * UPN + c], wv0 = cw[FFW + c], wv1 = cw[UPN + FFW + c], wv2 = cw[2 * UPN + FFW + c], bg = cbv[c], bv = cbv[FFW + c];
+        const float g0 = bg + wg0 * t0g + wg1 * t1g + wg2 * h0g, v0 = bv + wv0 * t0v + wv1 * t1v + wv2 * h0v;
+        const float g1 = bg + wg0 * t1g + wg1 * h0g + wg2 * h1g, v1 = bv + wv0 * t1v + wv1 * h0v + wv2 * h1v;
+        Gb[(size_t)(256 * pm) * FFW + c] = (bf16)(cvt_pk_bf16(gelu_tanh_f(g0) * v0, 0.f) & 0xffffu);
+        Gb[(size_t)(256 * pm + 1) * FFW + c] = (bf16)(cvt_pk_bf16(gelu_tanh_f(g1) * v1, 0.f) & 0xffffu);
     }
 }
 
@@ -630,22 +673,27 @@
 #ifndef PH_MASK
 #define PH_MASK 0x1ff
 #endif
+#ifndef REP_PH
+#define REP_PH -1
+#endif
+#define NREP(k) ((REP_PH == (k)) ? 2 : 1)
 #define IN(k) (((PH_MASK >> (k)) & 1) && lo <= (k) && (k) < hi)
 #define BOTH(k) (IN(k) && IN((k) + 1))
     float* fctl = (float*)ctl;
 
-    if (IN(0)) { p0_prologue(args, lds, vcu, G); if (BOTH(0)) GRID_BAR(); }
+    if (IN(0)) { for (int rep = 0; rep < NREP(0); ++rep) p0_prologue(args, lds, vcu, G); if (BOTH(0)) GRID_BAR(); }
 
     if (IN(1)) {
         pg8::Gemm g{(const bf16*)(ws + WS_H), (const bf16*)(ws + WS_WIN), M, INC, DM}; pg8::StaticOrder S; S.init(M, INC, G, bx);
         pg8::EpiProj E{(bf16*)(ws + WS_GU), (bf16*)(ws + WS_GV), (bf16*)(ws + WS_XR), (bf16*)(ws + WS_GYR), (bf16*)(ws + WS_SGA), (bf16*)(ws + WS_SGB), fctl + CW_VSUM, fctl + CW_VSQ};
         pg8::gemm_phase<pg8::EpiProj, pg8::StaticOrder, PG8_ALIGN, PG8_SP2>(lds, g, S, E);
+        if (NREP(1) == 2) { pg8::EpiProj E2 = E; E2.vsum = fctl + CW_DUMMY; E2.vsq = fctl + CW_DUMMY + M; pg8::gemm_phase<pg8::EpiProj, pg8::StaticOrder, PG8_ALIGN, PG8_SP2>(lds, g, S, E2); }
         if (BOTH(1)) GRID_BAR();
     }
 
     if (IN(2)) {
-        for (int u = bx; u < NB * LH * 4; u += G) mixer_b_unit(args, lds, u);
-        for (int u = bx; u < NB * (SEQ / CHUNK) * 8; u += G) mixer_a_unit(args, lds, u);
+        for (int rep = 0; rep < NREP(20); ++rep) for (int u = bx; u < NB * LH * 4; u += G) mixer_b_unit(args, lds, u);
+        for (int rep = 0; rep < NREP(21); ++rep) for (int u = bx; u < NB * (SEQ / CHUNK) * 8; u += G) mixer_a_unit(args, lds, u);
         if (BOTH(2)) GRID_BAR();
     }
 
@@ -656,6 +704,14 @@
         { pg8::Gemm g{(const bf16*)(ws + WS_YB), (const bf16*)(ws + WS_PB), M, DM, LW}; pg8::StaticOrder S; S.init(M, DM, G, bx);
           pg8::EpiPB E{(const bf16*)(ws + WS_SGB), (const float*)(ws + WS_M1), (bf16*)(ws + WS_MRG)};
           pg8::gemm_phase<pg8::EpiPB, pg8::StaticOrder, PG8_ALIGN, PG8_SP2>(lds, g, S, E); }
+        if (NREP(3) == 2) {
+        { pg8::Gemm g{(const bf16*)(ws + WS_YA), (const bf16*)(ws + WS_PA), M, DM, SGW}; pg8::StaticOrder S; S.init(M, DM, G, bx);
+          pg8::EpiPA E{(const bf16*)(ws + WS_SGA), (float*)(ws + WS_M1)};
+          pg8::gemm_phase<pg8::EpiPA, pg8::StaticOrder, PG8_ALIGN, PG8_SP2>(lds, g, S, E); }
+        { pg8::Gemm g{(const bf16*)(ws + WS_YB), (const bf16*)(ws + WS_PB), M, DM, LW}; pg8::StaticOrder S; S.init(M, DM, G, bx);
+          pg8::EpiPB E{(const bf16*)(ws + WS_SGB), (const float*)(ws + WS_M1), (bf16*)(ws + WS_MRG)};
+          pg8::gemm_phase<pg8::EpiPB, pg8::StaticOrder, PG8_ALIGN, PG8_SP2>(lds, g, S, E); }
+        }
         if (BOTH(3)) GRID_BAR();
     }
 
@@ -663,22 +719,25 @@
         pg8::Gemm g{(const bf16*)(ws + WS_MRG), (const bf16*)(ws + WS_WOUT), M, DM, DM}; pg8::StaticOrder S; S.init(M, DM, G, bx);
         pg8::EpiResid<true> E{args.in[0], (float*)(ws + WS_X1), (bf16*)(ws + WS_X1B), args.in[17], fctl + CW_RSS2};
         pg8::gemm_phase<pg8::EpiResid<true>, pg8::StaticOrder, PG8_ALIGN, PG8_SP2>(lds, g, S, E);
+        if (NREP(4) == 2) { pg8::EpiResid<true> E2 = E; E2.rowss = fctl + CW_DUMMY; pg8::gemm_phase<pg8::EpiResid<true>, pg8::StaticOrder, PG8_ALIGN, PG8_SP2>(lds, g, S, E2); }
         if (BOTH(4)) GRID_BAR();
     }
 
     if (IN(5)) {
         pg8::Gemm g{(const bf16*)(ws + WS_X1B), (const bf16*)(ws + WS_WUP), M, UPN, DM}; pg8::StaticOrder S; S.init(M, UPN, G, bx);
-        pg8::EpiUp E{(bf16*)(ws + WS_UP), fctl + CW_RSS2};
-        pg8::gemm_phase<pg8::EpiUp, pg8::StaticOrder, PG8_ALIGN, PG8_SP2>(lds, g, S, E);
+        pg8::EpiUpGate E{(bf16*)(ws + WS_G), fctl + CW_RSS2, args.in[19], args.in[20], (float*)(ws + WS_HEAD), (float*)(ws + WS_TAIL), (LAS float*)(lds + HALO_OFF)};
+        pg8::gemm_phase<pg8::EpiUpGate, pg8::StaticOrder, PG8_ALIGN, PG8_SP2>(lds, g, S, E);
+        if (NREP(5) == 2) pg8::gemm_phase<pg8::EpiUpGate, pg8::StaticOrder, PG8_ALIGN, PG8_SP2>(lds, g, S, E);
         if (BOTH(5)) GRID_BAR();
     }
 
-    if (IN(6)) { p6_convgate(args, vcu, G); if (BOTH(6)) GRID_BAR(); }
+    if (IN(6)) { for (int rep = 0; rep < NREP(6); ++rep) p6_fixup(args, vcu, G); if (BOTH(6)) GRID_BAR(); }
 
     if (IN(7)) {
         pg8::Gemm g{(const bf16*)(ws + WS_G), (const bf16*)(ws + WS_WDN), M, DM, FFW}; pg8::StaticOrder S; S.init(M, DM, G, bx);
         pg8::EpiResid<false> E{(const float*)(ws + WS_X1), args.out, nullptr, nullptr, fctl + CW_RSS3};
         pg8::gemm_phase<pg8::EpiResid<false>, pg8::StaticOrder, PG8_ALIGN, PG8_SP2>(lds, g, S, E);
+        if (NREP(7) == 2) { pg8::EpiResid<false> E2 = E; E2.rowss = fctl + CW_DUMMY; pg8::gemm_phase<pg8::EpiResid<false>, pg8::StaticOrder, PG8_ALIGN, PG8_SP2>(lds, g, S, E2); }
         if (BOTH(7)) GRID_BAR();
     }
 
```

After: 4.247 ms. Within noise of the previous version (-1.9%).
